# Optimization experiments

Measured on AMD Instinct MI355X. Metric: run time of the kernel, lower is better.

The kernel has to match this reference:

```python
"""Two-layer hybrid streaming encoder trunk: one inference step for two request groups sharing the same weights.

Layer i even: half-step SwiGLU -> [multi-scale causal pooling mixer (A) | differential attention with T5 bias (B)]
  as parallel head groups of one combined input projection and one output projection -> half-step SwiGLU
  -> sigmoid-gated per-layer input embedding.
Layer i odd: half-step SwiGLU -> HGRN2 gated linear recurrence with state expansion (C) -> half-step SwiGLU
  -> sigmoid-gated per-layer input embedding.
Every sub-layer is DeepNorm post-normalised: x <- LayerNorm(ALPHA * x + f(x)).
Token mixing is chunk-causal (CHUNK frames); pooling and the recurrence are per-frame causal.

Inputs
  x_prompt     (BATCH, SEQ, D_MODEL)             first SEQ frames of new streams, positions 0..SEQ-1
  x_sample     (DEC_BATCH, DEC_SEQ, D_MODEL)     next frames, positions PAST_LEN..PAST_LEN+DEC_SEQ-1
  cache_diff_k (N_EVEN, DEC_BATCH, PAST_LEN, DA_HEADS, 2*DA_HALF)   keys, [k1 | k2] per head
  cache_diff_v (N_EVEN, DEC_BATCH, PAST_LEN, DA_HEADS, DA_VDIM)
  state_pool   (N_EVEN, DEC_BATCH, POOL_HIST, POOL_WIDTH)  last 15 pooling-input rows
  state_hgrn   (N_ODD, DEC_BATCH, HG_HEADS, HG_DK, HG_DV)  recurrent matrix state
  p_prompt     (DEPTH, BATCH, SEQ, PLE_DIM), p_sample (DEPTH, DEC_BATCH, DEC_SEQ, PLE_DIM)
  weights as built in setup_inputs()
Output tuple
  y_prompt        (BATCH, SEQ, D_MODEL)
  y_sample        (DEC_BATCH, DEC_SEQ, D_MODEL)
  new_k_prompt    (N_EVEN, BATCH, SEQ, DA_HEADS, 2*DA_HALF)
  new_v_prompt    (N_EVEN, BATCH, SEQ, DA_HEADS, DA_VDIM)
  new_k_sample    (N_EVEN, DEC_BATCH, DEC_SEQ, DA_HEADS, 2*DA_HALF)
  new_v_sample    (N_EVEN, DEC_BATCH, DEC_SEQ, DA_HEADS, DA_VDIM)
  new_pool_prompt (N_EVEN, BATCH, POOL_HIST, POOL_WIDTH)
  new_pool_sample (N_EVEN, DEC_BATCH, POOL_HIST, POOL_WIDTH)
  new_hgrn_prompt (N_ODD, BATCH, HG_HEADS, HG_DK, HG_DV)
  new_hgrn_sample (N_ODD, DEC_BATCH, HG_HEADS, HG_DK, HG_DV)
"""
import math
import jax, jax.numpy as jnp
from jax import lax

D_MODEL = 2048
BATCH = 16
SEQ = 2048
DEPTH = 2
DEC_BATCH = 32
DEC_SEQ = 64
PAST_LEN = 2048

CHUNK = 64
PLE_DIM = 256
D_FF = 5632
N_EVEN = (DEPTH + 1) // 2
N_ODD = DEPTH // 2
POOL_WINDOWS = (2, 4, 8, 16)
POOL_WIDTH = D_MODEL // 4
POOL_GROUP_DIM = POOL_WIDTH // len(POOL_WINDOWS)
POOL_HIST = max(POOL_WINDOWS) - 1
DA_VDIM = 128
DA_HALF = DA_VDIM // 2
DA_WIDTH = D_MODEL - POOL_WIDTH
DA_HEADS = DA_WIDTH // DA_VDIM
N_BUCKETS = 32
MAX_DISTANCE = 128
IN_EVEN = POOL_WIDTH + 3 * DA_WIDTH
HG_DK = 128
HG_DV = 128
HG_WIDTH = D_MODEL
HG_HEADS = HG_WIDTH // HG_DK
IN_ODD = 4 * HG_WIDTH
REC_BLOCK = 16
ALPHA = (2 * DEPTH) ** 0.25
BETA = (8 * DEPTH) ** -0.25
EPS = 1e-5
NEG = -1e30


def layer_norm(x, g, b):
    xf = x.astype(jnp.float32)
    mu = jnp.mean(xf, axis=-1, keepdims=True)
    var = jnp.mean(jnp.square(xf - mu), axis=-1, keepdims=True)
    y = (xf - mu) * lax.rsqrt(var + EPS) * g.astype(jnp.float32) + b.astype(jnp.float32)
    return y.astype(x.dtype)


def rms_norm(x, g):
    xf = x.astype(jnp.float32)
    return xf * lax.rsqrt(jnp.mean(jnp.square(xf), axis=-1, keepdims=True) + EPS) * g.astype(jnp.float32)


def swiglu(x, wg, wu, wd):
    return (jax.nn.silu(x @ wg) * (x @ wu)) @ wd


def t5_bucket(rel):
    nb = N_BUCKETS // 2
    max_exact = nb // 2
    n = jnp.abs(rel)
    nf = jnp.maximum(n, 1).astype(jnp.float32)
    large = max_exact + (jnp.log(nf / max_exact) / math.log(MAX_DISTANCE / max_exact)
                         * (nb - max_exact)).astype(jnp.int32)
    large = jnp.minimum(large, nb - 1)
    return jnp.where(rel > 0, nb, 0) + jnp.where(n < max_exact, n, large)


def pool_mixer(u, hist, start_pos, w_grp, scale):
    B, L, _ = u.shape
    full = jnp.concatenate([hist, u], axis=1).astype(jnp.float32)
    cs = jnp.cumsum(full, axis=1)
    cs = jnp.concatenate([jnp.zeros_like(cs[:, :1]), cs], axis=1)
    pos = start_pos + jnp.arange(L)
    outs = []
    for g, w in enumerate(POOL_WINDOWS):
        sl = slice(g * POOL_GROUP_DIM, (g + 1) * POOL_GROUP_DIM)
        s = cs[:, POOL_HIST + 1:POOL_HIST + 1 + L, sl] - cs[:, POOL_HIST + 1 - w:POOL_HIST + 1 - w + L, sl]
        cnt = jnp.minimum(pos + 1, w).astype(jnp.float32)[None, :, None]
        outs.append(s / cnt - full[:, POOL_HIST:, sl])
    pooled = jnp.stack(outs, axis=2)
    y = jnp.einsum('blgc,gcd->blgd', pooled, w_grp.astype(jnp.float32)).reshape(B, L, POOL_WIDTH)
    y = y * scale.astype(jnp.float32)
    return y.astype(u.dtype), full[:, -POOL_HIST:].astype(u.dtype)


def diff_attention(q1, q2, k1, k2, v, q_pos, k_pos, rel_bias, lam):
    B, Lq, H, _ = q1.shape
    bq = 128 if Lq % 128 == 0 else Lq
    nb = Lq // bq
    scale = DA_HALF ** -0.5
    k_chunk = k_pos // CHUNK

    def blocks(t):
        return t.reshape(B, nb, bq, *t.shape[2:]).swapaxes(0, 1)

    def one(args):
        qb1, qb2, qp = args
        rel = k_pos[None, :] - qp[:, None]
        bias = rel_bias[t5_bucket(rel)].transpose(2, 0, 1).astype(jnp.float32)
        mask = k_chunk[None, :] <= (qp // CHUNK)[:, None]

        def probs(qb, k):
            s = jnp.einsum('bqhd,bkhd->bhqk', qb, k).astype(jnp.float32) * scale + bias
            return jax.nn.softmax(jnp.where(mask, s, NEG), axis=-1)

        a = probs(qb1, k1) - lam * probs(qb2, k2)
        return jnp.einsum('bhqk,bkhe->bqhe', a.astype(v.dtype), v)

    o = lax.map(one, (blocks(q1), blocks(q2), q_pos.reshape(nb, bq)))
    return o.swapaxes(0, 1).reshape(B, Lq, H, v.shape[-1])


def even_mixer(x, k_cache, v_cache, pool_hist, layer_idx, w_in, w_out, pool_w, pool_scale,
               lam_q1, lam_k1, lam_q2, lam_k2, norm_g, rel_bias):
    B, L, _ = x.shape
    h = x @ w_in
    u = h[..., :POOL_WIDTH]
    q = h[..., POOL_WIDTH:POOL_WIDTH + DA_WIDTH].reshape(B, L, DA_HEADS, 2 * DA_HALF)
    k = h[..., POOL_WIDTH + DA_WIDTH:POOL_WIDTH + 2 * DA_WIDTH].reshape(B, L, DA_HEADS, 2 * DA_HALF)
    v = h[..., POOL_WIDTH + 2 * DA_WIDTH:].reshape(B, L, DA_HEADS, DA_VDIM)
    past = k_cache.shape[1]
    pool_out, new_hist = pool_mixer(u, pool_hist, past, pool_w, pool_scale)
    k_all = jnp.concatenate([k_cache, k], axis=1)
    v_all = jnp.concatenate([v_cache, v], axis=1)
    q_pos = past + jnp.arange(L, dtype=jnp.int32)
    k_pos = jnp.arange(past + L, dtype=jnp.int32)
    lam_init = 0.8 - 0.6 * math.exp(-0.3 * layer_idx)
    f32 = jnp.float32
    lam = (jnp.exp(jnp.sum(lam_q1.astype(f32) * lam_k1.astype(f32)))
           - jnp.exp(jnp.sum(lam_q2.astype(f32) * lam_k2.astype(f32))) + lam_init)
    o = diff_attention(q[..., :DA_HALF], q[..., DA_HALF:], k_all[..., :DA_HALF], k_all[..., DA_HALF:],
                       v_all, q_pos, k_pos, rel_bias, lam)
    o = (rms_norm(o, norm_g) * (1.0 - lam_init)).reshape(B, L, DA_WIDTH).astype(x.dtype)
    mix = jnp.concatenate([pool_out, o], axis=-1) @ w_out
    return mix, k, v, new_hist


def hgrn_scan(q, k, v, log_f, s0):
    B, L, H, DK = q.shape
    DV = v.shape[-1]
    blk = max(d for d in range(1, REC_BLOCK + 1) if L % d == 0)
    n = L // blk
    causal = jnp.tril(jnp.ones((blk, blk), bool))[None, :, :, None, None]

    def blocks(t):
        return t.reshape(B, n, blk, H, t.shape[-1]).swapaxes(0, 1)

    def step(S, inp):
        qc, kc, vc, gc = inp
        b = jnp.cumsum(gc, axis=1)
        o_inter = jnp.einsum('bthd,bhde->bthe', qc * jnp.exp(b), S)
        dec = jnp.exp(jnp.where(causal, b[:, :, None] - b[:, None, :], -jnp.inf))
        A = jnp.einsum('btshd,bshd->bhts', qc[:, :, None] * dec, kc)
        o_intra = jnp.einsum('bhts,bshe->bthe', A, vc)
        b_last = b[:, -1]
        S = (jnp.exp(b_last)[..., None] * S
             + jnp.einsum('bshd,bshe->bhde', kc * jnp.exp(b_last[:, None] - b), vc))
        return S, o_inter + o_intra

    S, o = lax.scan(step, s0, (blocks(q), blocks(k), blocks(v), blocks(log_f)))
    return o.swapaxes(0, 1).reshape(B, L, H, DV), S


def odd_mixer(x, s0, w_in, w_out, norm_g, lb):
    B, L, _ = x.shape
    f32 = jnp.float32
    h = (x @ w_in).reshape(B, L, 4, HG_HEADS, HG_DK)
    q = jax.nn.silu(h[:, :, 0].astype(f32))
    z = h[:, :, 1].astype(f32)
    inp = h[:, :, 2].astype(f32)
    gate = jax.nn.silu(h[:, :, 3].astype(f32))
    lb = lb.reshape(HG_HEADS, HG_DK)
    log_1mlb = jnp.log1p(-lb)
    log_f = jnp.logaddexp(jnp.log(lb), log_1mlb + jax.nn.log_sigmoid(z))
    k = jnp.exp(log_1mlb + jax.nn.log_sigmoid(-z))
    o, S = hgrn_scan(q, k, inp, log_f, s0.astype(f32))
    o = (rms_norm(o, norm_g) * gate).reshape(B, L, HG_WIDTH).astype(x.dtype)
    return o @ w_out, S.astype(x.dtype)


def trunk(x, p, k_cache, v_cache, pool_hist, hg_state, ln_g, ln_b, w_ffn_gate, w_ffn_up, w_ffn_down,
          w_ple_gate, w_ple_up, w_in_even, w_out_even, pool_w, pool_scale, lam_q1, lam_k1, lam_q2, lam_k2,
          diff_norm_g, rel_bias, w_in_odd, w_out_odd, hgrn_norm_g, lb_all):
    new_k, new_v, new_pool, new_s = [], [], [], []
    for i in range(DEPTH):
        x = layer_norm(ALPHA * x + 0.5 * swiglu(x, w_ffn_gate[i, 0], w_ffn_up[i, 0], w_ffn_down[i, 0]),
                       ln_g[i, 0], ln_b[i, 0])
        if i % 2 == 0:
            e = i // 2
            mix, k, v, ph = even_mixer(x, k_cache[e], v_cache[e], pool_hist[e], i, w_in_even[e], w_out_even[e],
                                       pool_w[e], pool_scale[e], lam_q1[e], lam_k1[e], lam_q2[e], lam_k2[e],
                                       diff_norm_g[e], rel_bias)
            new_k.append(k)
            new_v.append(v)
            new_pool.append(ph)
        else:
            o = i // 2
            mix, s = odd_mixer(x, hg_state[o], w_in_odd[o], w_out_odd[o], hgrn_norm_g[o], lb_all[i])
            new_s.append(s)
        x = layer_norm(ALPHA * x + mix, ln_g[i, 1], ln_b[i, 1])
        x = layer_norm(ALPHA * x + 0.5 * swiglu(x, w_ffn_gate[i, 1], w_ffn_up[i, 1], w_ffn_down[i, 1]),
                       ln_g[i, 2], ln_b[i, 2])
        x = x + jax.nn.sigmoid(x @ w_ple_gate[i]) * (p[i] @ w_ple_up[i])
    return x, jnp.stack(new_k), jnp.stack(new_v), jnp.stack(new_pool), jnp.stack(new_s)


def setup_inputs(seed: int = 0) -> dict:
    key = jax.random.key(seed)
    ks = iter(jax.random.split(key, 40))

    def nrm(shape, scale):
        return jax.random.normal(next(ks), shape, jnp.float32) * scale

    D = D_MODEL
    return {
        'x_prompt': nrm((BATCH, SEQ, D), 1.0),
        'x_sample': nrm((DEC_BATCH, DEC_SEQ, D), 1.0),
        'cache_diff_k': nrm((N_EVEN, DEC_BATCH, PAST_LEN, DA_HEADS, 2 * DA_HALF), 1.0),
        'cache_diff_v': nrm((N_EVEN, DEC_BATCH, PAST_LEN, DA_HEADS, DA_VDIM), 1.0),
        'state_pool': nrm((N_EVEN, DEC_BATCH, POOL_HIST, POOL_WIDTH), 1.0),
        'state_hgrn': nrm((N_ODD, DEC_BATCH, HG_HEADS, HG_DK, HG_DV), 0.5),
        'p_prompt': nrm((DEPTH, BATCH, SEQ, PLE_DIM), 1.0),
        'p_sample': nrm((DEPTH, DEC_BATCH, DEC_SEQ, PLE_DIM), 1.0),
        'ln_g': 1.0 + nrm((DEPTH, 3, D), 0.05),
        'ln_b': nrm((DEPTH, 3, D), 0.02),
        'w_ffn_gate': nrm((DEPTH, 2, D, D_FF), D ** -0.5),
        'w_ffn_up': nrm((DEPTH, 2, D, D_FF), D ** -0.5),
        'w_ffn_down': nrm((DEPTH, 2, D_FF, D), D_FF ** -0.5 * BETA),
        'w_ple_gate': nrm((DEPTH, D, D), D ** -0.5),
        'w_ple_up': nrm((DEPTH, PLE_DIM, D), PLE_DIM ** -0.5),
        'w_in_even': nrm((N_EVEN, D, IN_EVEN), D ** -0.5),
        'w_out_even': nrm((N_EVEN, POOL_WIDTH + DA_WIDTH, D), (POOL_WIDTH + DA_WIDTH) ** -0.5 * BETA),
        'pool_w': nrm((N_EVEN, len(POOL_WINDOWS), POOL_GROUP_DIM, POOL_GROUP_DIM), POOL_GROUP_DIM ** -0.5),
        'pool_scale': 1.0 + nrm((N_EVEN, POOL_WIDTH), 0.1),
        'lam_q1': nrm((N_EVEN, DA_HALF), 0.1),
        'lam_k1': nrm((N_EVEN, DA_HALF), 0.1),
        'lam_q2': nrm((N_EVEN, DA_HALF), 0.1),
        'lam_k2': nrm((N_EVEN, DA_HALF), 0.1),
        'diff_norm_g': 1.0 + nrm((N_EVEN, DA_VDIM), 0.05),
        'rel_bias': nrm((N_BUCKETS, DA_HEADS), 0.5),
        'w_in_odd': nrm((N_ODD, D, IN_ODD), D ** -0.5),
        'w_out_odd': nrm((N_ODD, HG_WIDTH, D), HG_WIDTH ** -0.5 * BETA),
        'hgrn_norm_g': 1.0 + nrm((N_ODD, HG_DV), 0.05),
        'hgrn_lb_logits': nrm((DEPTH, HG_WIDTH), 0.5),
    }


def reference(x_prompt, x_sample, cache_diff_k, cache_diff_v, state_pool, state_hgrn, p_prompt, p_sample,
              ln_g, ln_b, w_ffn_gate, w_ffn_up, w_ffn_down, w_ple_gate, w_ple_up, w_in_even, w_out_even,
              pool_w, pool_scale, lam_q1, lam_k1, lam_q2, lam_k2, diff_norm_g, rel_bias, w_in_odd, w_out_odd,
              hgrn_norm_g, hgrn_lb_logits):
    lbp = jax.nn.softmax(hgrn_lb_logits.astype(jnp.float32), axis=0)
    lb_all = jnp.cumsum(lbp, axis=0) - lbp[0]
    weights = (ln_g, ln_b, w_ffn_gate, w_ffn_up, w_ffn_down, w_ple_gate, w_ple_up, w_in_even, w_out_even,
               pool_w, pool_scale, lam_q1, lam_k1, lam_q2, lam_k2, diff_norm_g, rel_bias, w_in_odd, w_out_odd,
               hgrn_norm_g, lb_all)
    B = x_prompt.shape[0]
    dt = x_prompt.dtype
    empty_k = jnp.zeros((N_EVEN, B, 0, DA_HEADS, 2 * DA_HALF), dt)
    empty_v = jnp.zeros((N_EVEN, B, 0, DA_HEADS, DA_VDIM), dt)
    zero_pool = jnp.zeros((N_EVEN, B, POOL_HIST, POOL_WIDTH), dt)
    zero_s = jnp.zeros((N_ODD, B, HG_HEADS, HG_DK, HG_DV), dt)
    y_prompt, k_p, v_p, pool_p, s_p = trunk(x_prompt, p_prompt, empty_k, empty_v, zero_pool, zero_s, *weights)
    y_sample, k_s, v_s, pool_s, s_s = trunk(x_sample, p_sample, cache_diff_k, cache_diff_v, state_pool,
                                            state_hgrn, *weights)
    return (y_prompt, y_sample, k_p, v_p, k_s, v_s, pool_p, pool_s, s_p, s_s)
```

## Files before the change

kernel.hip:

```cpp
#include <hip/hip_runtime.h>
#include <cstdio>
#include <cstdint>

#ifndef MK_ONE_LAUNCH
#define MK_ONE_LAUNCH 1
#endif

#ifndef REP_P0
#define REP_P0 1
#endif
#ifndef REP_UP
#define REP_UP 1
#endif
#ifndef REP_ATT
#define REP_ATT 1
#endif
#ifndef REP_POOL
#define REP_POOL 1
#endif
#ifndef REP_HG
#define REP_HG 1
#endif
#ifndef REP_LN
#define REP_LN 1
#endif
#ifndef REP_DN
#define REP_DN 1
#endif
#ifndef REP_INE
#define REP_INE 1
#endif
#define LAS __attribute__((address_space(3)))
#define GAS __attribute__((address_space(1)))
typedef unsigned short bf16_t;
typedef short bf16x8 __attribute__((ext_vector_type(8)));
typedef short s16x4 __attribute__((ext_vector_type(4)));
typedef float f32x2 __attribute__((ext_vector_type(2)));
typedef float f32x4 __attribute__((ext_vector_type(4)));
typedef float f32x16 __attribute__((ext_vector_type(16)));
typedef unsigned u32x2 __attribute__((ext_vector_type(2)));
typedef unsigned u32x4 __attribute__((ext_vector_type(4)));

constexpr int D = 2048, FF = 5632, MP = 32768, MS = 2048, M = MP + MS, SEQ = 2048, DSEQ = 64, NB_P = 16, NB_S = 32, PAST = 2048;
constexpr int PLE = 256, POOLW = 512, DAW = 1536, NH = 12, HD = 128, IN_EVEN = 5120, IN_ODD = 8192, HGH = 16;
constexpr float ALPHA = 1.4142135623730951f, LN_EPS = 1e-5f, LOG2E = 1.4426950408889634f;
constexpr float QSCALE = 0.125f * LOG2E;
constexpr float LAM_INIT = 0.2f;

constexpr size_t MiB = 1u << 20;
constexpr size_t WS_CTL = 0, CTL_ZERO_BYTES = 1 * MiB;
constexpr size_t WS_TAB = 1 * MiB;
constexpr size_t TAB_BIAS = 0;
constexpr size_t TAB_LB = 16384;
constexpr size_t TAB_PWT = 65536;
constexpr size_t WS_WGU = 2 * MiB;
constexpr size_t WS_WD = WS_WGU + 176 * MiB;
constexpr size_t WS_WINE = WS_WD + 88 * MiB;
constexpr size_t WS_WOUTE = WS_WINE + 20 * MiB;
constexpr size_t WS_WINO = WS_WOUTE + 8 * MiB;
constexpr size_t WS_WOUTO = WS_WINO + 32 * MiB;
constexpr size_t WS_WPG = WS_WOUTO + 8 * MiB;
constexpr size_t WS_WPU = WS_WPG + 16 * MiB;
constexpr size_t WS_X = WS_WPU + 2 * MiB;
constexpr size_t WS_XB = WS_X + 272 * MiB;
constexpr size_t WS_PB = WS_XB + 136 * MiB;
constexpr size_t WS_R = WS_PB + 34 * MiB;
constexpr size_t WS_H = WS_R;
constexpr size_t WS_PU = WS_R;
constexpr size_t WS_U = WS_R;
constexpr size_t WS_QB = WS_U + 68 * MiB;
constexpr size_t WS_KB = WS_QB + 102 * MiB;
constexpr size_t WS_VB = WS_KB + 96 * MiB;
constexpr size_t WS_MIX = WS_R + 816 * MiB;
constexpr size_t WS_QE = WS_R;
constexpr size_t WS_KI = WS_QE + 136 * MiB;
constexpr size_t WS_VV = WS_KI + 136 * MiB;
constexpr size_t WS_GG = WS_VV + 136 * MiB;
constexpr size_t WS_KD = WS_GG + 136 * MiB;
constexpr size_t WS_EB = WS_KD + 136 * MiB;
static_assert(WS_EB + 17 * MiB <= WS_MIX && WS_VB + 96 * MiB <= WS_MIX && WS_H + 374 * MiB <= WS_MIX, "overlay map");
constexpr size_t WS_Z = WS_R + 374 * MiB;
constexpr size_t WS_END = WS_MIX + 136 * MiB;

constexpr int CW_BAR = 4096;
constexpr int CW_QATT = 64;

constexpr int LDS_BYTES = 147456;
constexpr int LDS_ATAB = 131072;
constexpr int LDS_MISC = 139264;

__device__ __forceinline__ unsigned cvt_pk_bf16(float lo, float hi) { unsigned r; asm volatile("v_cvt_pk_bf16_f32 %0, %1, %2" : "=v"(r) : "v"(lo), "v"(hi)); return r; }
__device__ __forceinline__ float bf2f(unsigned short b) { return __builtin_bit_cast(float, (unsigned)b << 16); }
__device__ __forceinline__ float bflo(unsigned w) { return __builtin_bit_cast(float, w << 16); }
__device__ __forceinline__ float bfhi(unsigned w) { return __builtin_bit_cast(float, w & 0xffff0000u); }
__device__ __forceinline__ float fast_exp2(float x) { return __builtin_amdgcn_exp2f(x); }
__device__ __forceinline__ float fast_rcp(float x) { return __builtin_amdgcn_rcpf(x); }
__device__ __forceinline__ float sigmoidf_(float x) { return fast_rcp(1.f + fast_exp2(-x * LOG2E)); }
__device__ __forceinline__ float wave_sum(float v) {
#pragma unroll
    for (int o = 1; o < 64; o <<= 1) v += __shfl_xor(v, o);
    return v;
}
#define LDS_WAIT() asm volatile("s_waitcnt lgkmcnt(0)" ::: "memory")
#define VM_WAIT() asm volatile("s_waitcnt vmcnt(0)" ::: "memory")

namespace pg8 {
constexpr int BM = 256, BK = 64, HALF = 128, HTB = HALF * BK * 2, STAGE_BYTES = 8 * HTB, NXCD = 8, WGM = 8;
__host__ __device__ __forceinline__ int lds_byte(int r, int c) { const int st = (r >> 4) * 2 + (c >> 5), rr = r & 15, cc = c & 31, ob = rr * 64 + cc * 2; return st * 1024 + (ob ^ (((ob >> 9) & 1) << 5)); }
__host__ __device__ __forceinline__ void stage_rc(int b, int& R, int& C) { const int st = b / 1024, sb = b % 1024, swz = sb ^ (((sb >> 9) & 1) << 5); R = (st >> 1) * 16 + swz / 64; C = (st & 1) * 32 + (swz % 64) / 2; }
__host__ __device__ __forceinline__ int perm32(int rho) { const int n = rho >> 4, i = rho & 15; return 8 * (i >> 2) + 4 * n + (i & 3); }
struct Unit { int pm, pn; };
struct Gemm { const bf16_t* A; const bf16_t* Bt; int M, N, K; };
struct StaticOrder {
    int nM, nN, nwg, G, c;
    __host__ __device__ void init(int M_, int N_, int G_, int c_) { nM = M_ / BM; nN = N_ / BM; nwg = nM * nN; G = G_; c = c_; }
    __host__ __device__ bool next(int i, Unit& u) const {
        const long L = (long)i * G + c; if (L >= nwg) return false;
        int wgid = (int)L; { const int q = nwg / NXCD, r = nwg % NXCD, xcd = wgid % NXCD, off = wgid / NXCD; wgid = (xcd < r ? xcd * (q + 1) : r * (q + 1) + (xcd - r) * q) + off; }
        const int nig = WGM * nN, gid = wgid / nig, fm = gid * WGM, gsz = (nM - fm) < WGM ? (nM - fm) : WGM;
        u.pm = fm + ((wgid % nig) % gsz); u.pn = (wgid % nig) / gsz; return true;
    }
    __device__ __forceinline__ void a_ready(const Unit&) const {}
    __device__ __forceinline__ void done(const Unit&) const {}
};

template <class Epi, class Sched, bool ALIGN_EPI = false, bool SP2 = false>
__device__ __forceinline__ void gemm_phase(LAS unsigned char* lds, const Gemm g, const Sched& S, const Epi& E) {
    int tid = threadIdx.x; asm volatile("" : "+v"(tid));
    const int wid = __builtin_amdgcn_readfirstlane(tid >> 6), lane = tid & 63, wr = wid >> 2, wc = wid & 3, fr = lane & 15, fq = lane >> 4;
    int K = g.K; asm volatile("" : "+s"(K));
    const int nt = K / BK;
    unsigned voffA[2], voffB[2];
#pragma unroll
    for (int i = 0; i < 2; ++i) { int R, C; stage_rc(tid * 16 + i * 8192, R, C); const int Rb = Epi::PERM ? ((R & ~31) + perm32(R & 31)) : R;
        voffA[i] = (unsigned)(R * K + C) * 2u; voffB[i] = (unsigned)(Rb * K + C) * 2u; }
    const size_t kstep = (size_t)(BK * 2);
    const size_t hstep = (size_t)HALF * K * 2;
    const size_t tstep = 2 * hstep;
    const unsigned ldsw = (unsigned)wid * 1024u;
    const int aoff = lds_byte(wr * 64 + fr, fq * 8), boff = lds_byte(wc * 32 + fr, fq * 8);
#define PG8_SA(b, h) (((b) * 2 + (h)) * HTB)
#define PG8_SB(b, h) ((4 + (b) * 2 + (h)) * HTB)
#define PG8_STAGE(bufoff, gbase, voff) do { _Pragma("unroll") for (int _i = 0; _i < 2; ++_i) \
        __builtin_amdgcn_global_load_lds((const unsigned*)((const char*)(gbase) + (voff)[_i]), (LAS unsigned*)(lds + (bufoff) + ldsw + _i * 8192), 16, 0, 0); } while (0)
#define PG8_LDA(dst, b, h) do { _Pragma("unroll") for (int m = 0; m < 4; ++m) _Pragma("unroll") for (int k = 0; k < 2; ++k) dst[m][k] = *(const LAS bf16x8*)(lds + PG8_SA(b, h) + aoff + m * 2048 + k * 1024); } while (0)
#define PG8_LDB(dst, b, h) do { _Pragma("unroll") for (int n = 0; n < 2; ++n) _Pragma("unroll") for (int k = 0; k < 2; ++k) dst[n][k] = *(const LAS bf16x8*)(lds + PG8_SB(b, h) + boff + n * 2048 + k * 1024); } while (0)
#define PG8_MMA(ai, bj, At, Bt) do { __builtin_amdgcn_s_setprio(1); _Pragma("unroll") for (int m = 0; m < 4; ++m) _Pragma("unroll") for (int n = 0; n < 2; ++n) _Pragma("unroll") for (int k = 0; k < 2; ++k) \
        acc[ai][bj][m][n] = __builtin_amdgcn_mfma_f32_16x16x32_bf16(Bt[n][k], At[m][k], acc[ai][bj][m][n], 0, 0, 0); __builtin_amdgcn_s_setprio(0); } while (0)
#define PG8_WAIT_V(n) asm volatile("s_waitcnt vmcnt(" #n ")" ::: "memory")
#define PG8_WAIT_L(n) asm volatile("s_waitcnt lgkmcnt(" #n ")" ::: "memory")
#define PG8_BAR __builtin_amdgcn_s_barrier()
#define PG8_SCHED __builtin_amdgcn_sched_barrier(0)
    Unit cur, nxt; int ui = 0;
    if (!S.next(0, cur)) return;
    f32x4 acc[2][2][4][2];
#pragma unroll
    for (int a = 0; a < 2; ++a)
#pragma unroll
        for (int b = 0; b < 2; ++b)
#pragma unroll
            for (int m = 0; m < 4; ++m)
#pragma unroll
                for (int n = 0; n < 2; ++n) acc[a][b][m][n] = (f32x4){0.f, 0.f, 0.f, 0.f};
    bf16x8 At[4][2], B0[2][2], B1[2][2];
    const char* cA = (const char*)g.A + (size_t)cur.pm * tstep; const char* cB = (const char*)g.Bt + (size_t)cur.pn * tstep;
    S.a_ready(cur);
    if constexpr (SP2) {
        PG8_STAGE(PG8_SB(0, 0), cB, voffB); PG8_STAGE(PG8_SB(0, 1), cB + hstep, voffB); PG8_STAGE(PG8_SA(0, 0), cA, voffA); PG8_STAGE(PG8_SA(0, 1), cA + hstep, voffA);
        if (wr == 1) PG8_BAR;
        PG8_WAIT_V(2); PG8_BAR;
        PG8_STAGE(PG8_SB(1, 0), cB + kstep, voffB); PG8_STAGE(PG8_SA(1, 0), cA + kstep, voffA); PG8_STAGE(PG8_SB(1, 1), cB + hstep + kstep, voffB);
        PG8_WAIT_V(6); PG8_BAR;
    } else {
        PG8_STAGE(PG8_SB(0, 0), cB, voffB); PG8_STAGE(PG8_SA(0, 0), cA, voffA); PG8_STAGE(PG8_SB(0, 1), cB + hstep, voffB); PG8_STAGE(PG8_SA(0, 1), cA + hstep, voffA);
        if (wr == 1) PG8_BAR;
        PG8_WAIT_V(4); PG8_BAR;
        PG8_STAGE(PG8_SB(1, 0), cB + kstep, voffB); PG8_STAGE(PG8_SA(1, 0), cA + kstep, voffA); PG8_STAGE(PG8_SB(1, 1), cB + hstep + kstep, voffB);
        PG8_WAIT_V(6); PG8_BAR;
    }
    for (;;) {
        const bool has_next = S.next(ui + 1, nxt);
        const char* nA = has_next ? (const char*)g.A + (size_t)nxt.pm * tstep : cA; const char* nB = has_next ? (const char*)g.Bt + (size_t)nxt.pn * tstep : cB;
        for (int t = 0; t < nt; t += 2) {
            const bool last = (t == nt - 2);
            const char* a1 = cA + (size_t)(t + 1) * kstep;
            const char* a2 = last ? nA : cA + (size_t)(t + 2) * kstep; const char* b2 = last ? nB : cB + (size_t)(t + 2) * kstep;
            const char* a3 = a2 + kstep; const char* b3 = b2 + kstep;
            if (last && has_next) S.a_ready(nxt);
            if constexpr (SP2) {
            PG8_LDB(B0, 0, 0); PG8_LDB(B1, 0, 1); PG8_SCHED; PG8_LDA(At, 0, 0); PG8_STAGE(PG8_SA(1, 1), a1 + hstep, voffA);
            PG8_WAIT_V(8); PG8_WAIT_L(0); PG8_BAR; PG8_MMA(0, 0, At, B0); PG8_MMA(0, 1, At, B1); PG8_BAR; PG8_SCHED;
            PG8_LDA(At, 0, 1); PG8_STAGE(PG8_SB(0, 0), b2, voffB); PG8_STAGE(PG8_SB(0, 1), b2 + hstep, voffB); PG8_STAGE(PG8_SA(0, 0), a2, voffA);
            PG8_WAIT_V(8); PG8_WAIT_L(0); PG8_BAR; PG8_MMA(1, 0, At, B0); PG8_MMA(1, 1, At, B1); PG8_BAR; PG8_SCHED;
            PG8_LDB(B0, 1, 0); PG8_LDB(B1, 1, 1); PG8_SCHED; PG8_LDA(At, 1, 0); PG8_STAGE(PG8_SA(0, 1), a2 + hstep, voffA);
            PG8_WAIT_V(8); PG8_WAIT_L(0); PG8_BAR; PG8_MMA(0, 0, At, B0); PG8_MMA(0, 1, At, B1); PG8_BAR; PG8_SCHED;
            PG8_LDA(At, 1, 1); PG8_STAGE(PG8_SB(1, 0), b3, voffB); PG8_STAGE(PG8_SB(1, 1), b3 + hstep, voffB); PG8_STAGE(PG8_SA(1, 0), a3, voffA);
            PG8_WAIT_V(8); PG8_WAIT_L(0); PG8_BAR; PG8_MMA(1, 0, At, B0); PG8_MMA(1, 1, At, B1); PG8_BAR; PG8_SCHED;
            } else {
            PG8_LDB(B0, 0, 0); PG8_SCHED; PG8_LDA(At, 0, 0); PG8_STAGE(PG8_SA(1, 1), a1 + hstep, voffA);
            PG8_WAIT_L(8); PG8_BAR; PG8_WAIT_L(0); PG8_MMA(0, 0, At, B0); PG8_BAR; PG8_SCHED;
            PG8_LDB(B1, 0, 1); PG8_STAGE(PG8_SB(0, 0), b2, voffB);
            PG8_BAR; PG8_WAIT_L(0); PG8_MMA(0, 1, At, B1); PG8_BAR;
            PG8_LDA(At, 0, 1); PG8_STAGE(PG8_SA(0, 0), a2, voffA);
            PG8_BAR; PG8_WAIT_L(0); PG8_MMA(1, 0, At, B0); PG8_BAR; PG8_SCHED;
            PG8_STAGE(PG8_SB(0, 1), b2 + hstep, voffB);
            PG8_WAIT_V(6); PG8_BAR; PG8_MMA(1, 1, At, B1); PG8_BAR;
            PG8_LDB(B0, 1, 0); PG8_SCHED; PG8_LDA(At, 1, 0); PG8_STAGE(PG8_SA(0, 1), a2 + hstep, voffA);
            PG8_WAIT_L(8); PG8_BAR; PG8_WAIT_L(0); PG8_MMA(0, 0, At, B0); PG8_BAR; PG8_SCHED;
            PG8_LDB(B1, 1, 1); PG8_STAGE(PG8_SB(1, 0), b3, voffB);
            PG8_BAR; PG8_WAIT_L(0); PG8_MMA(0, 1, At, B1); PG8_BAR;
            PG8_LDA(At, 1, 1); PG8_STAGE(PG8_SA(1, 0), a3, voffA);
            PG8_BAR; PG8_WAIT_L(0); PG8_MMA(1, 0, At, B0); PG8_BAR; PG8_SCHED;
            PG8_STAGE(PG8_SB(1, 1), b3 + hstep, voffB);
            PG8_WAIT_V(6); PG8_BAR; PG8_MMA(1, 1, At, B1); PG8_BAR;
            }
        }
        if constexpr (ALIGN_EPI) { if (wr == 0) PG8_BAR; }
        E(acc, cur, wr, wc, fr, fq); S.done(cur);
        if (!has_next) break;
#pragma unroll
        for (int a = 0; a < 2; ++a)
#pragma unroll
            for (int b = 0; b < 2; ++b)
#pragma unroll
                for (int m = 0; m < 4; ++m)
#pragma unroll
                    for (int n = 0; n < 2; ++n) acc[a][b][m][n] = (f32x4){0.f, 0.f, 0.f, 0.f};
        cur = nxt; cA = nA; cB = nB; ++ui;
        if constexpr (ALIGN_EPI) { if (wr == 1) PG8_BAR; }
    }
    PG8_WAIT_V(0);
    if constexpr (!ALIGN_EPI) { if (wr == 0) PG8_BAR; }
    PG8_BAR;
#undef PG8_SA
#undef PG8_SB
#undef PG8_STAGE
#undef PG8_LDA
#undef PG8_LDB
#undef PG8_MMA
#undef PG8_WAIT_V
#undef PG8_WAIT_L
#undef PG8_BAR
#undef PG8_SCHED
}

typedef const f32x4 (&AccRef)[2][2][4][2];
__device__ __forceinline__ u32x4 pack8(f32x4 a, f32x4 b) { u32x4 w; w.x = cvt_pk_bf16(a[0], a[1]); w.y = cvt_pk_bf16(a[2], a[3]); w.z = cvt_pk_bf16(b[0], b[1]); w.w = cvt_pk_bf16(b[2], b[3]); return w; }
__device__ __forceinline__ f32x4 silu4(f32x4 g) { f32x4 r;
#pragma unroll
    for (int i = 0; i < 4; ++i) r[i] = g[i] * fast_rcp(1.f + fast_exp2(-g[i] * LOG2E));
    return r; }

struct EpiFfnUp { static constexpr bool PERM = true;
    bf16_t* H;
    __device__ __forceinline__ void operator()(AccRef acc, const Unit& u, int wr, int wc, int fr, int fq) const {
        const int row0 = u.pm * BM + wr * 64 + fr, col0 = u.pn * HALF + wc * 32 + 8 * fq;
#pragma unroll
        for (int ai = 0; ai < 2; ++ai)
#pragma unroll
            for (int m = 0; m < 4; ++m) { bf16_t* p = H + (size_t)(row0 + ai * HALF + m * 16) * FF + col0;
                const f32x4 h0 = silu4(acc[ai][0][m][0]) * acc[ai][1][m][0], h1 = silu4(acc[ai][0][m][1]) * acc[ai][1][m][1];
                *(u32x4*)p = pack8(h0, h1); }
    }
};
struct EpiResid { static constexpr bool PERM = true;
    const float* xs0; const float* xs1; float* Z; float alpha, beta;
    __device__ __forceinline__ void operator()(AccRef acc, const Unit& u, int wr, int wc, int fr, int fq) const {
        const int row0 = u.pm * BM + wr * 64 + fr, col0 = u.pn * BM + wc * 32 + 8 * fq;
        const float* xs = (u.pm < MP / BM) ? xs0 : xs1 - (size_t)MP * D;
#pragma unroll
        for (int ai = 0; ai < 2; ++ai)
#pragma unroll
            for (int m = 0; m < 4; ++m) { const size_t off = (size_t)(row0 + ai * HALF + m * 16) * D + col0;
#pragma unroll
                for (int bj = 0; bj < 2; ++bj) { const f32x4 x0 = *(const f32x4*)(xs + off + bj * HALF), x1 = *(const f32x4*)(xs + off + bj * HALF + 4);
                    *(f32x4*)(Z + off + bj * HALF) = x0 * alpha + acc[ai][bj][m][0] * beta; *(f32x4*)(Z + off + bj * HALF + 4) = x1 * alpha + acc[ai][bj][m][1] * beta; } }
    }
};
struct EpiInEven { static constexpr bool PERM = true;
    float* U; bf16_t* QB; bf16_t* KB; bf16_t* VB; float* nk0; float* nk1; float* nv0; float* nv1;
    __device__ __forceinline__ void operator()(AccRef acc, const Unit& u, int wr, int wc, int fr, int fq) const {
        const int row0 = u.pm * BM + wr * 64 + fr, cin = wc * 32 + 8 * fq; const bool prompt = u.pm < MP / BM;
        if (u.pn < 2) {
            const int col0 = u.pn * BM + cin;
#pragma unroll
            for (int ai = 0; ai < 2; ++ai)
#pragma unroll
                for (int m = 0; m < 4; ++m) { float* p = U + (size_t)(row0 + ai * HALF + m * 16) * POOLW + col0;
#pragma unroll
                    for (int bj = 0; bj < 2; ++bj) { *(f32x4*)(p + bj * HALF) = acc[ai][bj][m][0]; *(f32x4*)(p + bj * HALF + 4) = acc[ai][bj][m][1]; } }
        } else if (u.pn < 8) {
            const int col0 = (u.pn - 2) * BM + cin;
#pragma unroll
            for (int ai = 0; ai < 2; ++ai)
#pragma unroll
                for (int m = 0; m < 4; ++m) { bf16_t* p = QB + (size_t)(row0 + ai * HALF + m * 16) * DAW + col0;
#pragma unroll
                    for (int bj = 0; bj < 2; ++bj) *(u32x4*)(p + bj * HALF) = pack8(acc[ai][bj][m][0] * QSCALE, acc[ai][bj][m][1] * QSCALE); }
        } else {
            const bool isk = u.pn < 14; const int col0 = (u.pn - (isk ? 8 : 14)) * BM + cin;
            float* o32 = isk ? (prompt ? nk0 : nk1 - (size_t)MP * DAW) : (prompt ? nv0 : nv1 - (size_t)MP * DAW);
            bf16_t* o16 = isk ? KB : VB;
#pragma unroll
            for (int ai = 0; ai < 2; ++ai)
#pragma unroll
                for (int m = 0; m < 4; ++m) { const size_t off = (size_t)(row0 + ai * HALF + m * 16) * DAW + col0;
#pragma unroll
                    for (int bj = 0; bj < 2; ++bj) { *(f32x4*)(o32 + off + bj * HALF) = acc[ai][bj][m][0]; *(f32x4*)(o32 + off + bj * HALF + 4) = acc[ai][bj][m][1];
                        if (prompt) *(u32x4*)(o16 + off + bj * HALF) = pack8(acc[ai][bj][m][0], acc[ai][bj][m][1]); } }
        }
    }
};
__device__ __forceinline__ float scan16(float x) {
#define DPP_SHR(v, n) __builtin_bit_cast(float, __builtin_amdgcn_update_dpp(0, __builtin_bit_cast(int, v), 0x110 + (n), 0xf, 0xf, true))
    x += DPP_SHR(x, 1); x += DPP_SHR(x, 2); x += DPP_SHR(x, 4); x += DPP_SHR(x, 8);
#undef DPP_SHR
    return x; }
struct EpiInOdd { static constexpr bool PERM = true;
    unsigned char* wsb; const float* lbv;
    __device__ __forceinline__ void operator()(AccRef acc, const Unit& u, int wr, int wc, int fr, int fq) const {
        const int row0 = u.pm * BM + wr * 64 + fr, cb = (u.pn >> 1) * HALF + wc * 32 + 8 * fq;
#define AT(T, base, boff) ((T*)(wsb + (size_t)(unsigned)((base) + (boff))))
        if ((u.pn & 1) == 0) {
            const f32x4 lb0 = *(const f32x4*)(lbv + cb), lb1 = *(const f32x4*)(lbv + cb + 4);
            const int l15 = (int)((threadIdx.x & 48u) | 15u);
#pragma unroll
            for (int ai = 0; ai < 2; ++ai)
#pragma unroll
                for (int m = 0; m < 4; ++m) { const int row = row0 + ai * HALF + m * 16; const unsigned off = ((unsigned)row * D + cb) * 2u;
                    f32x4 qe[2], ki[2], kd[2]; float* e = AT(float, (unsigned)WS_EB, ((unsigned)(row >> 4) * D + cb) * 4u);
#pragma unroll
                    for (int n = 0; n < 2; ++n)
#pragma unroll
                        for (int i = 0; i < 4; ++i) { const float q = acc[ai][0][m][n][i], z = acc[ai][1][m][n][i], lb = n ? lb1[i] : lb0[i];
                            const float sg = fast_rcp(1.f + fast_exp2(-z * LOG2E)); const float f = lb + (1.f - lb) * sg, kk = (1.f - lb) * (1.f - sg);
                            const float b = scan16(__builtin_amdgcn_logf(f)); const float bl = __shfl(b, l15, 64);
                            qe[n][i] = q * fast_rcp(1.f + fast_exp2(-q * LOG2E)) * fast_exp2(b); ki[n][i] = kk * fast_exp2(-b); kd[n][i] = kk * fast_exp2(bl - b);
                            if (fr == 15) e[4 * n + i] = fast_exp2(b); }
                    *AT(u32x4, (unsigned)WS_QE, off) = pack8(qe[0], qe[1]); *AT(u32x4, (unsigned)WS_KI, off) = pack8(ki[0], ki[1]); *AT(u32x4, (unsigned)WS_KD, off) = pack8(kd[0], kd[1]);
                    __builtin_amdgcn_sched_barrier(0); }
        } else {
#pragma unroll
            for (int ai = 0; ai < 2; ++ai)
#pragma unroll
                for (int m = 0; m < 4; ++m) { const unsigned off = ((unsigned)(row0 + ai * HALF + m * 16) * D + cb) * 2u;
                    *AT(u32x4, (unsigned)WS_VV, off) = pack8(acc[ai][0][m][0], acc[ai][0][m][1]); *AT(u32x4, (unsigned)WS_GG, off) = pack8(silu4(acc[ai][1][m][0]), silu4(acc[ai][1][m][1])); }
        }
#undef AT
    }
};
struct EpiBf16 { static constexpr bool PERM = true;
    bf16_t* O; int ldc;
    __device__ __forceinline__ void operator()(AccRef acc, const Unit& u, int wr, int wc, int fr, int fq) const {
        const int row0 = u.pm * BM + wr * 64 + fr, col0 = u.pn * BM + wc * 32 + 8 * fq;
#pragma unroll
        for (int ai = 0; ai < 2; ++ai)
#pragma unroll
            for (int m = 0; m < 4; ++m) { bf16_t* p = O + (size_t)(row0 + ai * HALF + m * 16) * ldc + col0;
#pragma unroll
                for (int bj = 0; bj < 2; ++bj) *(u32x4*)(p + bj * HALF) = pack8(acc[ai][bj][m][0], acc[ai][bj][m][1]); }
    }
};
struct EpiPle { static constexpr bool PERM = true;
    float* X; bf16_t* XB; const bf16_t* PU; float* y0; float* y1; int last;
    __device__ __forceinline__ void operator()(AccRef acc, const Unit& u, int wr, int wc, int fr, int fq) const {
        const int row0 = u.pm * BM + wr * 64 + fr, col0 = u.pn * BM + wc * 32 + 8 * fq;
        float* yo = (u.pm < MP / BM) ? y0 : y1 - (size_t)MP * D;
#pragma unroll
        for (int ai = 0; ai < 2; ++ai)
#pragma unroll
            for (int m = 0; m < 4; ++m) { const size_t off = (size_t)(row0 + ai * HALF + m * 16) * D + col0;
#pragma unroll
                for (int bj = 0; bj < 2; ++bj) { const size_t o = off + bj * HALF;
                    const f32x4 x0 = *(const f32x4*)(X + o), x1 = *(const f32x4*)(X + o + 4); const u32x4 pw = *(const u32x4*)(PU + o);
                    const f32x4 p0 = {bflo(pw.x), bfhi(pw.x), bflo(pw.y), bfhi(pw.y)}, p1 = {bflo(pw.z), bfhi(pw.z), bflo(pw.w), bfhi(pw.w)};
                    f32x4 r0, r1;
#pragma unroll
                    for (int i = 0; i < 4; ++i) { r0[i] = x0[i] + sigmoidf_(acc[ai][bj][m][0][i]) * p0[i]; r1[i] = x1[i] + sigmoidf_(acc[ai][bj][m][1][i]) * p1[i]; }
                    if (last) { *(f32x4*)(yo + o) = r0; *(f32x4*)(yo + o + 4) = r1; }
                    else { *(f32x4*)(X + o) = r0; *(f32x4*)(X + o + 4) = r1; *(u32x4*)(XB + o) = pack8(r0, r1); } } }
    }
};
}

#define XB_TMO      128
#define XB_XCNT(j)  (256  + 64 * (j))
#define XB_XSUB(j)  (1280 + 64 * (j))
#define XB_XGEN(j)  (2304 + 64 * (j))
#define XB_TOP      3328
#define XB_TOPGEN   3392
#define XCD_BAR_WORDS 3456
#define XB_SPIN_CAP (1u << 18)
__device__ __forceinline__ unsigned xb_ld(unsigned* p)              { return __hip_atomic_load(p, __ATOMIC_RELAXED, __HIP_MEMORY_SCOPE_AGENT); }
__device__ __forceinline__ unsigned xb_add(unsigned* p, unsigned v) { return __hip_atomic_fetch_add(p, v, __ATOMIC_RELAXED, __HIP_MEMORY_SCOPE_AGENT); }
__device__ __forceinline__ unsigned xb_xcc_id() { return (unsigned)__builtin_amdgcn_s_getreg((3 << 11) | 20) & 0xFu; }
#define XB_SPIN(cond, bar) do { unsigned _sp = 0; while (cond) { __builtin_amdgcn_s_sleep(1); \
    if ((++_sp & 255u) == 0u) { if (xb_ld(&(bar)[XB_TMO])) break; if (_sp > XB_SPIN_CAP) { atomicAdd(&(bar)[XB_TMO], 1u); break; } } } } while (0)
struct XcdBarrier { unsigned* bar; unsigned x; volatile LAS unsigned* st; };
__device__ __forceinline__ XcdBarrier xcd_barrier_post(unsigned* bar, volatile LAS unsigned* st) {
    XcdBarrier b; b.bar = bar; b.x = xb_xcc_id(); b.st = st;
    if (threadIdx.x == 0) (void)xb_add(&bar[XB_XCNT(b.x)], 1u);
    return b;
}
__device__ __forceinline__ void xcd_barrier_complete(unsigned* bar, unsigned x, unsigned& nloc, unsigned& nx) {
    const unsigned G = gridDim.x * gridDim.y * gridDim.z;
    unsigned sum, cnt, mine, sp = 0u;
    for (;;) {
        sum = 0u; cnt = 0u; mine = 0u;
#pragma unroll
        for (unsigned j = 0; j < 16; ++j) { const unsigned c = xb_ld(&bar[XB_XCNT(j)]); sum += c; cnt += (c > 0u) ? 1u : 0u; mine = (j == x) ? c : mine; }
        if (sum == G) break;
        __builtin_amdgcn_s_sleep(1);
        if ((++sp & 255u) == 0u) { if (xb_ld(&bar[XB_TMO])) break; if (sp > XB_SPIN_CAP) { atomicAdd(&bar[XB_TMO], 1u); break; } }
    }
    nloc = mine > 0u ? mine : 1u; nx = cnt > 0u ? cnt : 1u;
}
__device__ __forceinline__ void xcd_barrier(const XcdBarrier& b) {
    asm volatile("s_waitcnt vmcnt(0)" ::: "memory");
    __syncthreads();
    if (threadIdx.x == 0) {
        unsigned* bar = b.bar;
        __builtin_amdgcn_s_waitcnt(0);
        unsigned nloc = b.st[0], nx = b.st[1];
        if (nloc == 0u) { xcd_barrier_complete(bar, b.x, nloc, nx); b.st[0] = nloc; b.st[1] = nx; }
        const unsigned old = xb_add(&bar[XB_XSUB(b.x)], 1u);
        const unsigned gen = old / nloc;
        if (old + 1u == (gen + 1u) * nloc) {
            __builtin_amdgcn_fence(__ATOMIC_RELEASE, "agent");
            asm volatile("s_waitcnt vmcnt(0)" ::: "memory");
            const unsigned og = xb_add(&bar[XB_TOP], 1u);
            const unsigned tg = og / nx;
            if (og + 1u == (tg + 1u) * nx) xb_add(&bar[XB_TOPGEN], 1u);
            else XB_SPIN(xb_ld(&bar[XB_TOPGEN]) == tg, bar);
            __builtin_amdgcn_fence(__ATOMIC_ACQUIRE, "agent");
            xb_add(&bar[XB_XGEN(b.x)], 1u);
            asm volatile("s_waitcnt vmcnt(0)" ::: "memory");
        } else {
            XB_SPIN(xb_ld(&bar[XB_XGEN(b.x)]) == gen, bar);
            __builtin_amdgcn_fence(__ATOMIC_ACQUIRE, "agent");
            asm volatile("s_waitcnt vmcnt(0)" ::: "memory");
        }
    }
    __syncthreads();
}

struct Args { const float* in[29]; float* out; unsigned char* ws; int ph_lo, ph_hi; };
enum { I_XP = 0, I_XS, I_CK, I_CV, I_SPOOL, I_SHG, I_PP, I_PS, I_LNG, I_LNB, I_WG, I_WU, I_WD, I_WPG, I_WPU, I_WINE, I_WOUTE, I_POOLW, I_POOLS,
       I_LQ1, I_LK1, I_LQ2, I_LK2, I_DNG, I_RELB, I_WINO, I_WOUTO, I_HNG, I_LBL };
constexpr size_t O_YP = 0, O_YS = O_YP + (size_t)MP * D, O_KP = O_YS + (size_t)MS * D, O_VP = O_KP + (size_t)MP * DAW, O_KS = O_VP + (size_t)MP * DAW, O_VS = O_KS + (size_t)MS * DAW,
                 O_PLP = O_VS + (size_t)MS * DAW, O_PLS = O_PLP + (size_t)NB_P * 15 * POOLW, O_HGP = O_PLS + (size_t)NB_S * 15 * POOLW, O_HGS = O_HGP + (size_t)NB_P * HGH * 128 * 128,
                 O_END = O_HGS + (size_t)NB_S * HGH * 128 * 128;

__device__ __forceinline__ void tr_item(const float* W, int K, int N, bf16_t* WT, int k0, int n0, int drow0, LAS float* scr, int lane) {
#pragma unroll 8
    for (int i = 0; i < 32; ++i) { const int kk = 2 * i + (lane >> 5); scr[kk * 33 + (lane & 31)] = W[(size_t)(k0 + kk) * N + n0 + (lane & 31)]; }
    LDS_WAIT(); asm volatile("" ::: "memory");
    const int c = lane & 7;
#pragma unroll
    for (int j = 0; j < 4; ++j) { const int n = (lane >> 3) + 8 * j; const LAS float* s = scr + (8 * c) * 33 + n;
        u32x4 o; o.x = cvt_pk_bf16(s[0 * 33], s[1 * 33]); o.y = cvt_pk_bf16(s[2 * 33], s[3 * 33]); o.z = cvt_pk_bf16(s[4 * 33], s[5 * 33]); o.w = cvt_pk_bf16(s[6 * 33], s[7 * 33]);
        *(u32x4*)(WT + (size_t)(drow0 + n) * K + k0 + 8 * c) = o; }
    LDS_WAIT(); asm volatile("" ::: "memory");
}
__device__ __forceinline__ void tr_matrix_item(const float* W, int K, int N, bf16_t* WT, int kind, int item, LAS float* scr, int lane) {
    const int nblk = N / 32, kb = item / nblk, nb = item % nblk, n0 = 32 * nb;
    const int drow0 = kind == 0 ? n0 : kind == 3 ? (512 * ((n0 & 2047) >> 7) + ((n0 >> 11) >> 1) * 256 + ((n0 >> 11) & 1) * 128 + (n0 & 127))
                                   : (256 * (n0 >> 7) + (n0 & 127) + (kind == 2 ? 128 : 0));
    tr_item(W, K, N, WT, 64 * kb, n0, drow0, scr, lane);
}
__device__ __forceinline__ int t5_bucket(int rel) {
    const int n = rel < 0 ? -rel : rel; int b;
    if (n < 8) b = n; else { b = 8 + (n >= 12) + (n >= 16) + (n >= 23) + (n >= 32) + (n >= 46) + (n >= 64) + (n >= 91); }
    return b + (rel > 0 ? 16 : 0);
}
__device__ __forceinline__ void p0_prologue(const Args& a, LAS unsigned char* lds, int vcu, int NGW) {
    int tid = threadIdx.x; asm volatile("" : "+v"(tid)); const int lane = tid & 63, wave = __builtin_amdgcn_readfirstlane(tid >> 6);
    const int gw = vcu * 8 + wave;
    unsigned char* ws = a.ws;
    LAS float* scr = (LAS float*)(lds + wave * 16384);
    constexpr int I_GU = (D / 64) * (FF / 32), I_DN = (FF / 64) * (D / 32), I_INE = (D / 64) * (IN_EVEN / 32), I_SQ = (D / 64) * (D / 32), I_INO = (D / 64) * (IN_ODD / 32), I_PU = (PLE / 64) * (D / 32);
    constexpr int NITEMS = 4 * (2 * I_GU + I_DN) + I_INE + I_SQ + I_INO + I_SQ + 2 * I_SQ + 2 * I_PU;
    constexpr int I_FFN = 2 * I_GU + I_DN;
    for (int it = gw; it < NITEMS; it += NGW) {
        int r = it;
        if (r < 4 * I_FFN) { const int s = r / I_FFN; r -= s * I_FFN;
            bf16_t* wgu = (bf16_t*)(ws + WS_WGU) + (size_t)s * 2 * FF * D; bf16_t* wd = (bf16_t*)(ws + WS_WD) + (size_t)s * D * FF;
            if (r < I_GU) tr_matrix_item(a.in[I_WG] + (size_t)s * D * FF, D, FF, wgu, 1, r, scr, lane);
            else if (r < 2 * I_GU) tr_matrix_item(a.in[I_WU] + (size_t)s * D * FF, D, FF, wgu, 2, r - I_GU, scr, lane);
            else tr_matrix_item(a.in[I_WD] + (size_t)s * FF * D, FF, D, wd, 0, r - 2 * I_GU, scr, lane);
            continue; }
        r -= 4 * I_FFN;
        if (r < I_INE) { tr_matrix_item(a.in[I_WINE], D, IN_EVEN, (bf16_t*)(ws + WS_WINE), 0, r, scr, lane); continue; } r -= I_INE;
        if (r < I_SQ) { tr_matrix_item(a.in[I_WOUTE], D, D, (bf16_t*)(ws + WS_WOUTE), 0, r, scr, lane); continue; } r -= I_SQ;
        if (r < I_INO) { tr_matrix_item(a.in[I_WINO], D, IN_ODD, (bf16_t*)(ws + WS_WINO), 3, r, scr, lane); continue; } r -= I_INO;
        if (r < I_SQ) { tr_matrix_item(a.in[I_WOUTO], D, D, (bf16_t*)(ws + WS_WOUTO), 0, r, scr, lane); continue; } r -= I_SQ;
        if (r < I_SQ) { tr_matrix_item(a.in[I_WPG], D, D, (bf16_t*)(ws + WS_WPG), 0, r, scr, lane); continue; } r -= I_SQ;
        if (r < I_SQ) { tr_matrix_item(a.in[I_WPG] + (size_t)D * D, D, D, (bf16_t*)(ws + WS_WPG) + (size_t)D * D, 0, r, scr, lane); continue; } r -= I_SQ;
        if (r < I_PU) { tr_matrix_item(a.in[I_WPU], PLE, D, (bf16_t*)(ws + WS_WPU), 0, r, scr, lane); continue; } r -= I_PU;
        tr_matrix_item(a.in[I_WPU] + (size_t)PLE * D, PLE, D, (bf16_t*)(ws + WS_WPU) + (size_t)D * PLE, 0, r, scr, lane);
    }
    { const size_t gt = (size_t)gw * 64 + lane, GT = (size_t)NGW * 64; bf16_t* XB = (bf16_t*)(ws + WS_XB);
      for (size_t i = gt; i < (size_t)M * D / 8; i += GT) { const size_t e = i * 8; const float* src = e < (size_t)MP * D ? a.in[I_XP] + e : a.in[I_XS] + (e - (size_t)MP * D);
          const f32x4 v0 = *(const f32x4*)src, v1 = *(const f32x4*)(src + 4); *(u32x4*)(XB + e) = pg8::pack8(v0, v1); }
      bf16_t* PB = (bf16_t*)(ws + WS_PB);
      for (size_t i = gt; i < (size_t)2 * M * PLE / 8; i += GT) { const size_t e = i * 8; const int l = (int)(e / ((size_t)M * PLE)); const size_t r = e - (size_t)l * M * PLE;
          const float* src = r < (size_t)MP * PLE ? a.in[I_PP] + (size_t)l * MP * PLE + r : a.in[I_PS] + (size_t)l * MS * PLE + (r - (size_t)MP * PLE);
          const f32x4 v0 = *(const f32x4*)src, v1 = *(const f32x4*)(src + 4); *(u32x4*)(PB + e) = pg8::pack8(v0, v1); }
      float* tb = (float*)(ws + WS_TAB + TAB_BIAS);
      for (size_t i = gt; i < (size_t)NH * 256; i += GT) { const int h = (int)(i >> 8), idx = (int)(i & 255); const int rel = idx - 191;
          const float* rb = a.in[I_RELB]; tb[i] = idx < 255 ? (rb[t5_bucket(rel) * NH + h] - rb[15 * NH + h]) * LOG2E : 0.f; }
      float* lbv = (float*)(ws + WS_TAB + TAB_LB);
      for (size_t i = gt; i < (size_t)D; i += GT) { const float l0 = a.in[I_LBL][i], l1 = a.in[I_LBL][D + i]; const float mx = fmaxf(l0, l1), e0 = __expf(l0 - mx), e1 = __expf(l1 - mx); lbv[i] = e1 / (e0 + e1); }
      bf16_t* pwt = (bf16_t*)(ws + WS_TAB + TAB_PWT);
      for (size_t i = gt; i < (size_t)4 * 128 * 128; i += GT) { const int g = (int)(i >> 14), n = (int)((i >> 7) & 127), k = (int)(i & 127);
          pwt[i] = (bf16_t)(cvt_pk_bf16(a.in[I_POOLW][((size_t)g * 128 + k) * 128 + n], 0.f) & 0xffffu); }
    }
}

__device__ __forceinline__ void ln_phase(const float* Z, float* X, bf16_t* XB, const float* g, const float* b, int vcu, int NGW) {
    int tid = threadIdx.x; asm volatile("" : "+v"(tid)); const int lane = tid & 63, wave = __builtin_amdgcn_readfirstlane(tid >> 6);
    const int gw = vcu * 8 + wave;
    f32x4 gv[8], bv[8];
#pragma unroll
    for (int j = 0; j < 8; ++j) { gv[j] = *(const f32x4*)(g + (j * 64 + lane) * 4); bv[j] = *(const f32x4*)(b + (j * 64 + lane) * 4); }
    for (int row = gw; row < M; row += NGW) {
        float* xr = X + (size_t)row * D; const float* zr = Z + (size_t)row * D; f32x4 v[8]; float s = 0.f;
#pragma unroll
        for (int j = 0; j < 8; ++j) { v[j] = *(const f32x4*)(zr + (j * 64 + lane) * 4); s += (v[j][0] + v[j][1]) + (v[j][2] + v[j][3]); }
        const float mean = wave_sum(s) * (1.f / D); float s2 = 0.f;
#pragma unroll
        for (int j = 0; j < 8; ++j) { v[j] = v[j] - mean; s2 += (v[j][0] * v[j][0] + v[j][1] * v[j][1]) + (v[j][2] * v[j][2] + v[j][3] * v[j][3]); }
        const float rstd = 1.f / sqrtf(wave_sum(s2) * (1.f / D) + LN_EPS);
        bf16_t* xb = XB + (size_t)row * D;
#pragma unroll
        for (int j = 0; j < 8; ++j) { const f32x4 o = v[j] * rstd * gv[j] + bv[j]; *(f32x4*)(xr + (j * 64 + lane) * 4) = o;
            u32x2 w; w.x = cvt_pk_bf16(o[0], o[1]); w.y = cvt_pk_bf16(o[2], o[3]); *(u32x2*)(xb + (j * 64 + lane) * 4) = w; }
    }
}

#define KSWZ(row, colB) ((row) * 256 + ((colB) ^ (((row) & 7) << 4)))
__device__ __forceinline__ int crow(int r, int hi) { return (r & 3) + 8 * (r >> 2) + 4 * hi; }
__device__ __forceinline__ void pool_phase(const Args& a, LAS unsigned char* lds) {
    int tid = threadIdx.x; asm volatile("" : "+v"(tid)); const int lane = tid & 63, wave = __builtin_amdgcn_readfirstlane(tid >> 6);
    const float* U = (const float*)(a.ws + WS_U); bf16_t* MIX = (bf16_t*)(a.ws + WS_MIX); const bf16_t* pwt = (const bf16_t*)(a.ws + WS_TAB + TAB_PWT);
    LAS float* full = (LAS float*)lds;
    LAS unsigned char* pa = lds + 40960;
    const int r32 = lane & 31, hi = lane >> 5;
    for (int unit = blockIdx.x; unit < (M / 64) * 4; unit += gridDim.x) {
        const int rb = unit >> 2, g = unit & 3, r0 = rb * 64; const bool smp = r0 >= MP;
        const int t0 = smp ? 0 : (r0 & (SEQ - 1)); const int bs = smp ? (r0 - MP) / DSEQ : 0;
        for (int p = tid; p < 79 * 32; p += 512) { const int i = p >> 5, c4 = (p & 31) * 4; const int t = t0 - 15 + i; f32x4 v = {0.f, 0.f, 0.f, 0.f};
            if (t >= 0) v = *(const f32x4*)(U + (size_t)(r0 - 15 + i) * POOLW + g * 128 + c4);
            else if (smp) v = *(const f32x4*)(a.in[I_SPOOL] + ((size_t)bs * 15 + (15 + t)) * POOLW + g * 128 + c4);
            *(LAS f32x4*)(full + i * 128 + c4) = v; }
        __syncthreads();
        { const int c = tid & 127, rq = tid >> 7, w = 2 << g;
          for (int tt = rq * 16; tt < rq * 16 + 16; ++tt) { float s = 0.f;
              for (int j = 0; j < w; ++j) s += full[(15 + tt - j) * 128 + c];
              const int cnt = smp ? w : ((t0 + tt + 1) < w ? (t0 + tt + 1) : w);
              const float pv = s / (float)cnt - full[(15 + tt) * 128 + c];
              *(LAS bf16_t*)(pa + KSWZ(tt, c * 2)) = (bf16_t)(cvt_pk_bf16(pv, 0.f) & 0xffffu); } }
        __syncthreads();
        { const int rt = wave >> 2, ct = wave & 3; f32x16 acc = {};
#pragma unroll
          for (int s = 0; s < 8; ++s) { const bf16x8 af = *(const LAS bf16x8*)(pa + KSWZ(32 * rt + r32, (16 * s + 8 * hi) * 2));
              const bf16x8 bfr = *(const bf16x8*)(pwt + ((size_t)g * 128 + 32 * ct + r32) * 128 + 16 * s + 8 * hi);
              acc = __builtin_amdgcn_mfma_f32_32x32x16_bf16(af, bfr, acc, 0, 0, 0); }
          const int n = g * 128 + 32 * ct + r32; const float sc = a.in[I_POOLS][n];
#pragma unroll
          for (int r = 0; r < 16; ++r) { const int row = r0 + 32 * rt + crow(r, hi); MIX[(size_t)row * D + n] = (bf16_t)(cvt_pk_bf16(acc[r] * sc, 0.f) & 0xffffu); } }
        __syncthreads();
    }
    { float* op = a.out + O_PLP; float* os = a.out + O_PLS;
      for (int i = blockIdx.x * 512 + tid; i < NB_P * 15 * POOLW; i += gridDim.x * 512) { const int c = i & 511, j = (i >> 9) % 15, b = i / (15 * POOLW); op[i] = U[((size_t)b * SEQ + SEQ - 15 + j) * POOLW + c]; }
      for (int i = blockIdx.x * 512 + tid; i < NB_S * 15 * POOLW; i += gridDim.x * 512) { const int c = i & 511, j = (i >> 9) % 15, b = i / (15 * POOLW); os[i] = U[((size_t)MP + (size_t)b * DSEQ + DSEQ - 15 + j) * POOLW + c]; } }
}

namespace att {
__device__ __forceinline__ int v_st(int k, int c) { const int kk = (k & ~0xC) | ((k & 4) << 1) | ((k & 8) >> 1); return ((kk >> 3) * 4 + (c >> 5)) * 512 + ((kk & 7) * 32 + (c & 31)) * 2; }
__device__ __forceinline__ int v_rd_base(int lane) { return ((lane & 3) << 3) | (((lane >> 2) & 3) << 6) | (((lane >> 4) & 1) << 5) | (((lane >> 5) & 1) << 8); }
constexpr int v_rd_off(int d0, int ks, int half) { return d0 * 512 + ks * 4096 + half * 2048; }
template <int OFF> __device__ __forceinline__ s16x4 tr_read(unsigned vb) { s16x4 r; asm volatile("ds_read_b64_tr_b16 %0, %1 offset:%2" : "=&v"(r) : "v"(vb), "i"(OFF) : "memory"); return r; }
template <int D0, int H> __device__ __forceinline__ void pv_half(f32x16& od, unsigned vb, bf16x8 pa0, bf16x8 pa1) {
    const s16x4 l0 = tr_read<v_rd_off(D0, 2 * H, 0)>(vb), h0 = tr_read<v_rd_off(D0, 2 * H, 1)>(vb), l1 = tr_read<v_rd_off(D0, 2 * H + 1, 0)>(vb), h1 = tr_read<v_rd_off(D0, 2 * H + 1, 1)>(vb);
    asm volatile("s_waitcnt lgkmcnt(0)" ::: "memory"); __builtin_amdgcn_sched_barrier(0);
#define PK(L, H_) (bf16x8){L[0], L[1], L[2], L[3], H_[0], H_[1], H_[2], H_[3]}
    od = __builtin_amdgcn_mfma_f32_32x32x16_bf16(pa0, PK(l0, h0), od, 0, 0, 0);
    od = __builtin_amdgcn_mfma_f32_32x32x16_bf16(pa1, PK(l1, h1), od, 0, 0, 0);
#undef PK
}
__device__ __forceinline__ u32x4 ld_bf8(const bf16_t* p) { return *(const u32x4*)p; }
__device__ __forceinline__ u32x4 ld_f8(const float* p) { const f32x4 a = *(const f32x4*)p, b = *(const f32x4*)(p + 4); return pg8::pack8(a, b); }

__device__ __forceinline__ void scores_h(f32x16& a, f32x16& b, const LAS unsigned char* Ks, int krow, const bf16x8* qr, int hi, bool near, const LAS float* tb, int idx) {
    a = (f32x16){}; b = (f32x16){};
#pragma unroll
    for (int d0 = 0; d0 < 4; ++d0) { const bf16x8 k0 = *(const LAS bf16x8*)(Ks + KSWZ(krow, (d0 * 16 + hi * 8) * 2)); a = __builtin_amdgcn_mfma_f32_32x32x16_bf16(k0, qr[d0], a, 0, 0, 0); }
#pragma unroll
    for (int d0 = 4; d0 < 8; ++d0) { const bf16x8 k0 = *(const LAS bf16x8*)(Ks + KSWZ(krow, (d0 * 16 + hi * 8) * 2)); b = __builtin_amdgcn_mfma_f32_32x32x16_bf16(k0, qr[d0], b, 0, 0, 0); }
    if (near) {
#pragma unroll
        for (int r = 0; r < 16; ++r) { const float v0 = tb[idx + (r & 3) + 8 * (r >> 2)]; a[r] += v0; b[r] += v0; }
    }
}
__device__ __forceinline__ float xhalf_max(float v) { auto rr = __builtin_amdgcn_permlane32_swap(__float_as_uint(v), __float_as_uint(v), false, false); return fmaxf(__uint_as_float(rr[0]), __uint_as_float(rr[1])); }
__device__ __forceinline__ float xhalf_sum(float v) { auto rr = __builtin_amdgcn_permlane32_swap(__float_as_uint(v), __float_as_uint(v), false, false); return __uint_as_float(rr[0]) + __uint_as_float(rr[1]); }
__device__ __forceinline__ void stat_update(float& m, float& l, const f32x16& x) {
    float mx = x[0];
#pragma unroll
    for (int r = 1; r < 16; ++r) mx = fmaxf(mx, x[r]);
    mx = xhalf_max(mx); const float mn = fmaxf(m, mx); float s = 0.f;
#pragma unroll
    for (int r = 0; r < 16; ++r) s += fast_exp2(x[r] - mn);
    l = l * fast_exp2(m - mn) + s; m = mn;
}
#define PK4(P, BASE, OUT) do { unsigned a0_ = cvt_pk_bf16(P[BASE + 0], P[BASE + 1]), a1_ = cvt_pk_bf16(P[BASE + 2], P[BASE + 3]);   \
    unsigned b0_ = cvt_pk_bf16(P[BASE + 4], P[BASE + 5]), b1_ = cvt_pk_bf16(P[BASE + 6], P[BASE + 7]);                              \
    auto r0_ = __builtin_amdgcn_permlane32_swap(a0_, b0_, false, false); auto r1_ = __builtin_amdgcn_permlane32_swap(a1_, b1_, false, false); \
    u32x4 w_ = {r0_[0], r1_[0], r0_[1], r1_[1]}; OUT = __builtin_bit_cast(bf16x8, w_); } while (0)

template <bool SAMPLE>
__device__ __forceinline__ void attn_unit(const Args& a, LAS unsigned char* lds, int uidx, int tid_in, int wave, float lam) {
    int tid = tid_in; asm volatile("" : "+v"(tid));
    const int lane = tid & 63, r32 = lane & 31, hi = lane >> 5;
    const bf16_t* QB = (const bf16_t*)(a.ws + WS_QB); const bf16_t* KB = (const bf16_t*)(a.ws + WS_KB); const bf16_t* VB = (const bf16_t*)(a.ws + WS_VB); bf16_t* MIX = (bf16_t*)(a.ws + WS_MIX);
    LAS float* tb = (LAS float*)(lds + LDS_ATAB);
    int b, h, qb = 0, h0 = 0;
    if (SAMPLE) { b = uidx / 3; h0 = (uidx % 3) * 4; h = h0 + (wave >> 1); }
    else { const int k = uidx; qb = 7 - k / (NB_P * NH); const int bh = k % (NB_P * NH); b = bh / NH; h = bh % NH; }
    const int nsteps = SAMPLE ? 33 : qb + 1;
    const int cw = SAMPLE ? 32 : 4 * qb + (wave >> 1);
    const size_t qrow = SAMPLE ? (size_t)MP + (size_t)b * DSEQ + 32 * (wave & 1) : (size_t)b * SEQ + qb * 256 + 32 * wave;
    if (SAMPLE) { for (int i = tid; i < 1024; i += 512) tb[i] = ((const float*)(a.ws + WS_TAB + TAB_BIAS))[(h0 + (i >> 8)) * 256 + (i & 255)]; }
    else { if (tid < 256) tb[tid] = ((const float*)(a.ws + WS_TAB + TAB_BIAS))[h * 256 + tid]; }
    const LAS float* tbw = tb + (SAMPLE ? 256 * (wave >> 1) : 0);
    bf16x8 qr[8];
    { const bf16_t* qp = QB + (qrow + r32) * DAW + h * HD + hi * 8;
#pragma unroll
      for (int d0 = 0; d0 < 8; ++d0) qr[d0] = *(const bf16x8*)(qp + d0 * 16); }
    const int sr = tid >> 4, sc = (tid & 15) * 8;
    const int kst0 = KSWZ(sr, sc * 2), kst1 = KSWZ(32 + sr, sc * 2), vst0 = v_st(sr, sc), vst1 = v_st(32 + sr, sc);
    float m1 = -1e30f, l1 = 0.f, m2 = -1e30f, l2 = 0.f;
    const int jlo = SAMPLE ? (wave >> 1) : 0, jhi = SAMPLE ? (wave >> 1) : 3;
    const int idxw = -64 * cw - 32 * (wave & 1) - r32 + 191 + 4 * hi;
#define ATT_STAGE(WITHV) do { _Pragma("unroll 1") for (int j = 0; j < 4; ++j) { LAS unsigned char* Ks = lds + j * 32768; LAS unsigned char* Vs = Ks + 16384;                    \
        if (SAMPLE) { const int hh = h0 + j; const float* kp; const float* vp; size_t rs;                                                                                  \
            if (s < 32) { const size_t o_ = (((size_t)b * PAST + 64 * s + sr) * NH + hh) * HD + sc; kp = a.in[I_CK] + o_; vp = a.in[I_CV] + o_; rs = (size_t)32 * NH * HD; }        \
            else { const size_t o_ = ((size_t)b * DSEQ + sr) * DAW + hh * HD + sc; kp = a.out + O_KS + o_; vp = a.out + O_VS + o_; rs = (size_t)32 * DAW; }                      \
            { const u32x4 k0 = ld_f8(kp), k1 = ld_f8(kp + rs); *(LAS u32x4*)(Ks + kst0) = k0; *(LAS u32x4*)(Ks + kst1) = k1; }                                             \
            if (WITHV) { const u32x4 v0 = ld_f8(vp), v1 = ld_f8(vp + rs); *(LAS u32x4*)(Vs + vst0) = v0; *(LAS u32x4*)(Vs + vst1) = v1; }                                    \
        } else { const size_t o_ = ((size_t)b * SEQ + 64 * (4 * s + j) + sr) * DAW + h * HD + sc;                                                                        \
            { const u32x4 k0 = ld_bf8(KB + o_), k1 = ld_bf8(KB + o_ + (size_t)32 * DAW); *(LAS u32x4*)(Ks + kst0) = k0; *(LAS u32x4*)(Ks + kst1) = k1; }                   \
            if (WITHV) { const u32x4 v0 = ld_bf8(VB + o_), v1 = ld_bf8(VB + o_ + (size_t)32 * DAW); *(LAS u32x4*)(Vs + vst0) = v0; *(LAS u32x4*)(Vs + vst1) = v1; } } } } while (0)
#pragma unroll 1
    for (int s = 0; s < nsteps; ++s) {
        ATT_STAGE(false);
        __syncthreads();
#pragma unroll 1
        for (int j = jlo; j <= jhi; ++j) { const int t = SAMPLE ? s : 4 * s + j;
            if (t > cw) break;
            const bool near = t >= cw - 2; const LAS unsigned char* Ks = lds + j * 32768; const int idx = near ? idxw + 64 * t : 0;
#pragma unroll
            for (int hf = 0; hf < 2; ++hf) { f32x16 x, y; scores_h(x, y, Ks, 32 * hf + r32, qr, hi, near, tbw, idx + 32 * hf); stat_update(m1, l1, x); stat_update(m2, l2, y); } }
        __syncthreads();
    }
    const float il1 = fast_rcp(xhalf_sum(l1)), cl2 = lam * fast_rcp(xhalf_sum(l2));
    f32x16 o[4] = {};
#pragma unroll 1
    for (int s = 0; s < nsteps; ++s) {
        ATT_STAGE(true);
        __syncthreads();
#pragma unroll 1
        for (int j = jlo; j <= jhi; ++j) { const int t = SAMPLE ? s : 4 * s + j;
            if (t > cw) break;
            const LAS unsigned char* Ks = lds + j * 32768; const bool near = t >= cw - 2; const int idx = near ? idxw + 64 * t : 0;
            const unsigned vb = (unsigned)(size_t)(Ks + 16384) + (unsigned)v_rd_base(lane);
            { f32x16 x, y; scores_h(x, y, Ks, r32, qr, hi, near, tbw, idx);
#pragma unroll
              for (int r = 0; r < 16; ++r) x[r] = fast_exp2(x[r] - m1) * il1 - fast_exp2(y[r] - m2) * cl2;
              bf16x8 pa0, pa1; PK4(x, 0, pa0); PK4(x, 8, pa1);
              pv_half<0, 0>(o[0], vb, pa0, pa1); pv_half<1, 0>(o[1], vb, pa0, pa1); pv_half<2, 0>(o[2], vb, pa0, pa1); pv_half<3, 0>(o[3], vb, pa0, pa1); }
            { f32x16 x, y; scores_h(x, y, Ks, 32 + r32, qr, hi, near, tbw, idx + 32);
#pragma unroll
              for (int r = 0; r < 16; ++r) x[r] = fast_exp2(x[r] - m1) * il1 - fast_exp2(y[r] - m2) * cl2;
              bf16x8 pa0, pa1; PK4(x, 0, pa0); PK4(x, 8, pa1);
              pv_half<0, 1>(o[0], vb, pa0, pa1); pv_half<1, 1>(o[1], vb, pa0, pa1); pv_half<2, 1>(o[2], vb, pa0, pa1); pv_half<3, 1>(o[3], vb, pa0, pa1); } }
        __syncthreads();
    }
#undef ATT_STAGE
    float ss[16];
#pragma unroll
    for (int r = 0; r < 16; ++r) { float v = o[0][r] * o[0][r] + o[1][r] * o[1][r] + o[2][r] * o[2][r] + o[3][r] * o[3][r];
#pragma unroll
        for (int sft = 1; sft < 32; sft <<= 1) v += __shfl_xor(v, sft);
        ss[r] = (1.f - LAM_INIT) / sqrtf(v * (1.f / HD) + LN_EPS); }
    float gq[4];
#pragma unroll
    for (int d0 = 0; d0 < 4; ++d0) gq[d0] = a.in[I_DNG][32 * d0 + r32];
#pragma unroll
    for (int r = 0; r < 16; ++r) { bf16_t* op = MIX + (qrow + crow(r, hi)) * D + POOLW + h * HD + r32;
#pragma unroll
        for (int d0 = 0; d0 < 4; ++d0) op[32 * d0] = (bf16_t)(cvt_pk_bf16(o[d0][r] * ss[r] * gq[d0], 0.f) & 0xffffu); }
}
constexpr int N_SAMPLE_UNITS = NB_S * 3, N_PROMPT_UNITS = NB_P * NH * 8, N_UNITS = N_SAMPLE_UNITS + N_PROMPT_UNITS;
}

__device__ __forceinline__ void attn_phase(const Args& a, LAS unsigned char* lds, int rep) {
    int tid = threadIdx.x; asm volatile("" : "+v"(tid)); const int lane = tid & 63, wave = __builtin_amdgcn_readfirstlane(tid >> 6);
    float lam;
    { const float p1 = a.in[I_LQ1][lane] * a.in[I_LK1][lane], p2 = a.in[I_LQ2][lane] * a.in[I_LK2][lane]; lam = __expf(wave_sum(p1)) - __expf(wave_sum(p2)) + LAM_INIT; }
    unsigned* qhead = (unsigned*)(a.ws + WS_CTL) + CW_QATT + 64 * rep;
    volatile LAS unsigned* bc = (volatile LAS unsigned*)(lds + LDS_MISC + 64);
    for (;;) {
        if (tid == 0) *bc = atomicAdd(qhead, 1u);
        __syncthreads();
        const int u = (int)*bc;
        __syncthreads();
        if (u >= att::N_UNITS) break;
        if (u < att::N_SAMPLE_UNITS) att::attn_unit<true>(a, lds, u, tid, wave, lam);
        else att::attn_unit<false>(a, lds, u - att::N_SAMPLE_UNITS, tid, wave, lam);
    }
}

namespace hg {
constexpr int SLOT = 21504, NSLOT = 5, OT = NSLOT * SLOT;
__device__ __forceinline__ s16x4 trr(unsigned addr) { s16x4 r; asm volatile("ds_read_b64_tr_b16 %0, %1" : "=&v"(r) : "v"(addr) : "memory"); return r; }
#define DPP_ROR(v, n) __builtin_bit_cast(float, __builtin_amdgcn_update_dpp(0, __builtin_bit_cast(int, v), 0x120 + (n), 0xf, 0xf, false))
__device__ __forceinline__ float sum16(float x) { x += DPP_ROR(x, 8); x += DPP_ROR(x, 4); x += DPP_ROR(x, 2); x += DPP_ROR(x, 1); return x; }
#undef DPP_ROR
}
__device__ __forceinline__ void hgrn_phase(const Args& a, LAS unsigned char* lds) {
    int tid = threadIdx.x; asm volatile("" : "+v"(tid)); const int lane = tid & 63, w = __builtin_amdgcn_readfirstlane(tid >> 6);
    const int g = lane >> 4, el = lane & 15;
    unsigned srcoff[5]; int dstoff[5];
#pragma unroll
    for (int i = 0; i < 5; ++i) { const int piece = 5 * (w & 3) + i, arr = piece >> 2, rg = piece & 3, row = 4 * rg + g;
        const unsigned abase = arr == 0 ? 0u : arr == 1 ? (unsigned)(WS_KI - WS_QE) : arr == 2 ? (unsigned)(WS_KD - WS_QE) : arr == 3 ? (unsigned)(WS_VV - WS_QE) : (unsigned)(WS_GG - WS_QE);
        srcoff[i] = abase + (unsigned)row * (D * 2) + (unsigned)((el ^ row) << 4); dstoff[i] = arr * 4096 + rg * 1024; }
    const unsigned aq0 = (unsigned)(el * 256 + 8 * (g & 1)), aqx = (unsigned)(g >> 1);
    const int tk = 4 * g + (el >> 2), pp = el & 3;
    const unsigned atr = (unsigned)(tk * 256 + 8 * (pp & 1));
    const int ftok = 4 * (w & 3) + g;
    const f32x4 gn0 = *(const f32x4*)(a.in[I_HNG] + 8 * el), gn1 = *(const f32x4*)(a.in[I_HNG] + 8 * el + 4);
    for (int unit = blockIdx.x; unit < NB_P * HGH + NB_S * HGH; unit += gridDim.x) {
        const bool smp = unit >= NB_P * HGH; const int bh = smp ? unit - NB_P * HGH : unit; const int b = bh >> 4, h = bh & 15;
        const int NC = smp ? DSEQ / 16 : SEQ / 16; const size_t row0 = smp ? (size_t)MP + (size_t)b * DSEQ : (size_t)b * SEQ;
        f32x4 S[8];
        if (smp) { const float* sp = a.in[I_SHG] + (((size_t)b * HGH + h) * 128 + 4 * g) * 128 + 16 * w + el;
#pragma unroll
            for (int mt = 0; mt < 8; ++mt)
#pragma unroll
                for (int r = 0; r < 4; ++r) S[mt][r] = sp[(size_t)(16 * mt + r) * 128]; }
        else {
#pragma unroll
            for (int mt = 0; mt < 8; ++mt) S[mt] = (f32x4){0.f, 0.f, 0.f, 0.f}; }
        const unsigned char* ubase = a.ws + WS_QE + row0 * (D * 2) + (size_t)h * 256;
        const float* ebase = (const float*)(a.ws + WS_EB) + (row0 >> 4) * D + h * 128 + (lane & 31) * 4;
        bf16_t* obase = (bf16_t*)(a.ws + WS_MIX) + (row0 + ftok) * D + h * 128 + 8 * el;
        asm volatile("s_waitcnt vmcnt(0)" ::: "memory");
#pragma unroll
        for (int mt = 0; mt < 8; ++mt) asm volatile("" : "+v"(S[mt]));
#define HG_DMA(c, slotp) do { if (w < 4) { const int cc_ = (c) < NC ? (c) : NC - 1; const unsigned char* ub_ = ubase + (size_t)cc_ * (16 * D * 2);                     \
        _Pragma("unroll") for (int i_ = 0; i_ < 5; ++i_) __builtin_amdgcn_global_load_lds((const unsigned*)(ub_ + srcoff[i_]), (LAS unsigned*)((slotp) + dstoff[i_]), 16, 0, 0);     \
        if (w == 0) __builtin_amdgcn_global_load_lds((const unsigned*)(ebase + (size_t)cc_ * D), (LAS unsigned*)((slotp) + 20480), 16, 0, 0); } } while (0)
        HG_DMA(0, lds); HG_DMA(1, lds + hg::SLOT); HG_DMA(2, lds + 2 * hg::SLOT);
        int si = 0;
#pragma unroll 1
        for (int c = 0; c <= NC; ++c) {
            if (w == 0) asm volatile("s_waitcnt vmcnt(12)" ::: "memory"); else if (w < 4) asm volatile("s_waitcnt vmcnt(10)" ::: "memory");
            asm volatile("s_waitcnt lgkmcnt(0)" ::: "memory"); __builtin_amdgcn_s_barrier(); asm volatile("" ::: "memory");
            { const int s3 = si + 3 >= hg::NSLOT ? si + 3 - hg::NSLOT : si + 3; HG_DMA(c + 3, lds + s3 * hg::SLOT); }
            const LAS unsigned char* sl = lds + si * hg::SLOT; const unsigned slb = (unsigned)(size_t)sl;
            if (c < NC) {
                f32x4 oacc = {0.f, 0.f, 0.f, 0.f};
                bf16x8 qf[4];
#pragma unroll
                for (int ks = 0; ks < 4; ++ks) { const unsigned c0 = (unsigned)(4 * ks) + aqx;
                    const u32x2 lo = *(const LAS u32x2*)(sl + aq0 + (((c0) ^ (unsigned)el) << 4)), hi2 = *(const LAS u32x2*)(sl + aq0 + (((c0 + 2) ^ (unsigned)el) << 4));
                    u32x4 qv = {lo.x, lo.y, hi2.x, hi2.y}; qf[ks] = __builtin_bit_cast(bf16x8, qv);
                    u32x4 sv = {cvt_pk_bf16(S[2 * ks][0], S[2 * ks][1]), cvt_pk_bf16(S[2 * ks][2], S[2 * ks][3]), cvt_pk_bf16(S[2 * ks + 1][0], S[2 * ks + 1][1]), cvt_pk_bf16(S[2 * ks + 1][2], S[2 * ks + 1][3])};
                    oacc = __builtin_amdgcn_mfma_f32_16x16x32_bf16(qf[ks], __builtin_bit_cast(bf16x8, sv), oacc, 0, 0, 0); }
                f32x4 at = {0.f, 0.f, 0.f, 0.f};
#pragma unroll
                for (int ks = 0; ks < 4; ++ks) { const unsigned c0 = (unsigned)(4 * ks) + aqx;
                    const u32x2 lo = *(const LAS u32x2*)(sl + 4096 + aq0 + (((c0) ^ (unsigned)el) << 4)), hi2 = *(const LAS u32x2*)(sl + 4096 + aq0 + (((c0 + 2) ^ (unsigned)el) << 4));
                    u32x4 kv = {lo.x, lo.y, hi2.x, hi2.y};
                    at = __builtin_amdgcn_mfma_f32_16x16x32_bf16(__builtin_bit_cast(bf16x8, kv), qf[ks], at, 0, 0, 0); }
#pragma unroll
                for (int r = 0; r < 4; ++r) at[r] = (4 * g + r <= el) ? at[r] : 0.f;
                const s16x4 vt = hg::trr(slb + 12288 + atr + ((((unsigned)(2 * w) + (unsigned)(pp >> 1)) ^ (unsigned)tk) << 4));
                s16x4 kt[8];
#pragma unroll
                for (int mt = 0; mt < 8; ++mt) kt[mt] = hg::trr(slb + 8192 + atr + ((((unsigned)(2 * mt) + (unsigned)(pp >> 1)) ^ (unsigned)tk) << 4));
                asm volatile("s_waitcnt lgkmcnt(0)" ::: "memory"); __builtin_amdgcn_sched_barrier(0);
                const bf16x8 vfr = {vt[0], vt[1], vt[2], vt[3], 0, 0, 0, 0};
                { u32x4 av = {cvt_pk_bf16(at[0], at[1]), cvt_pk_bf16(at[2], at[3]), 0u, 0u};
                  oacc = __builtin_amdgcn_mfma_f32_16x16x32_bf16(__builtin_bit_cast(bf16x8, av), vfr, oacc, 0, 0, 0); }
#pragma unroll
                for (int mt = 0; mt < 8; ++mt) { const f32x4 e4 = *(const LAS f32x4*)(sl + 20480 + (16 * mt + 4 * g) * 4);
                    const bf16x8 kfr = {kt[mt][0], kt[mt][1], kt[mt][2], kt[mt][3], 0, 0, 0, 0};
                    S[mt] = __builtin_amdgcn_mfma_f32_16x16x32_bf16(kfr, vfr, S[mt] * e4, 0, 0, 0); }
                LAS float* ot = (LAS float*)(lds + hg::OT + (c & 1) * 8192) + (4 * g) * 128 + 16 * w + el;
#pragma unroll
                for (int r = 0; r < 4; ++r) ot[r * 128] = oacc[r];
            }
            if (w >= 4 && c > 0) {
                const int sp = si == 0 ? hg::NSLOT - 1 : si - 1;
                const LAS float* ot = (const LAS float*)(lds + hg::OT + ((c - 1) & 1) * 8192) + ftok * 128 + 8 * el;
                const f32x4 o0 = *(const LAS f32x4*)ot, o1 = *(const LAS f32x4*)(ot + 4);
                const u32x4 gw = *(const LAS u32x4*)(lds + sp * hg::SLOT + 16384 + ftok * 256 + ((el ^ ftok) << 4));
                float ssq = (o0[0] * o0[0] + o0[1] * o0[1]) + (o0[2] * o0[2] + o0[3] * o0[3]) + (o1[0] * o1[0] + o1[1] * o1[1]) + (o1[2] * o1[2] + o1[3] * o1[3]);
                ssq = hg::sum16(ssq); const float rstd = 1.f / sqrtf(ssq * (1.f / 128) + LN_EPS);
                const f32x4 g0 = {bflo(gw.x), bfhi(gw.x), bflo(gw.y), bfhi(gw.y)}, g1 = {bflo(gw.z), bfhi(gw.z), bflo(gw.w), bfhi(gw.w)};
                *(u32x4*)(obase + (size_t)(16 * (c - 1)) * D) = pg8::pack8(o0 * rstd * gn0 * g0, o1 * rstd * gn1 * g1);
            }
            si = si + 1 >= hg::NSLOT ? 0 : si + 1;
        }
#undef HG_DMA
        asm volatile("s_waitcnt vmcnt(0)" ::: "memory");
        { float* sp = a.out + (smp ? O_HGS : O_HGP) + (((size_t)b * HGH + h) * 128 + 4 * g) * 128 + 16 * w + el;
#pragma unroll
          for (int mt = 0; mt < 8; ++mt)
#pragma unroll
              for (int r = 0; r < 4; ++r) sp[(size_t)(16 * mt + r) * 128] = S[mt][r]; }
        asm volatile("s_waitcnt vmcnt(0) lgkmcnt(0)" ::: "memory"); __builtin_amdgcn_s_barrier(); asm volatile("" ::: "memory");
    }
}

constexpr int N_PHASES = 25;
__global__ void __launch_bounds__(512, 2) fwd(Args a) {
    extern __shared__ __attribute__((aligned(16))) unsigned char lds_raw[];
    LAS unsigned char* lds = (LAS unsigned char*)lds_raw;
    const int tid = threadIdx.x;
    const int G = gridDim.x; const int vcu = (G % 8 == 0) ? ((int)blockIdx.x % 8) * (G / 8) + (int)blockIdx.x / 8 : (int)blockIdx.x;
    const int NGW = G * 8;
    for (int u = tid; u < 64; u += 512) ((LAS unsigned*)(lds + LDS_MISC))[u] = 0u;
    __syncthreads();
#if MK_ONE_LAUNCH
    XcdBarrier bar = xcd_barrier_post((unsigned*)(a.ws + WS_CTL) + CW_BAR, (volatile LAS unsigned*)(lds + LDS_MISC + 32));
#define GRID_BAR() xcd_barrier(bar)
#else
#define GRID_BAR() do {} while (0)
#endif
    const int lo = a.ph_lo, hi = a.ph_hi;
#ifndef PHASE_MASK
#define PHASE_MASK 0xFFFF
#endif
#define KIND(n) (((PHASE_MASK) >> (n)) & 1)
#define IN(k) (lo <= (k) && (k) < hi)
#define SEAM(k) do { if (IN(k) && IN((k) + 1)) GRID_BAR(); } while (0)
#define WSP(T, off) ((T*)(wsp_() + (off)))
    auto wsp_ = [&]() -> unsigned char* { unsigned char* p_ = a.ws; asm volatile("" : "+s"(p_)); return p_; };
#define X WSP(float, WS_X)
#define XB WSP(bf16_t, WS_XB)
#define H WSP(bf16_t, WS_H)
#define MIX WSP(bf16_t, WS_MIX)
#define PU WSP(bf16_t, WS_PU)
#define Zb WSP(float, WS_Z)

    if (KIND(0) && IN(0)) { for (int rep = 0; rep < REP_P0; ++rep) p0_prologue(a, lds, vcu, NGW); } SEAM(0);

#pragma unroll
    for (int l = 0; l < 2; ++l) {
        const int pb = 1 + 12 * l;
        const float* lng = a.in[I_LNG] + (size_t)l * 3 * D; const float* lnb = a.in[I_LNB] + (size_t)l * 3 * D;
#pragma unroll
        for (int j = 0; j < 2; ++j) {
            const int p = pb + 7 * j; const int s = 2 * l + j;
            if (KIND(1) && IN(p)) { pg8::Gemm g{(l == 1 && j == 0) ? MIX : XB  , (const bf16_t*)(wsp_() + WS_WGU) + (size_t)s * 2 * FF * D, M, 2 * FF, D}; pg8::StaticOrder S; S.init(M, 2 * FF, G, (int)blockIdx.x);
                pg8::EpiFfnUp E{H}; for (int rep = 0; rep < REP_UP; ++rep) pg8::gemm_phase<pg8::EpiFfnUp, pg8::StaticOrder, true, true>(lds, g, S, E); }
            SEAM(p);
            if (KIND(2) && IN(p + 1)) { pg8::Gemm g{H, (const bf16_t*)(wsp_() + WS_WD) + (size_t)s * D * FF, M, D, FF}; pg8::StaticOrder S; S.init(M, D, G, (int)blockIdx.x);
                const bool first = (l == 0 && j == 0);
                pg8::EpiResid E{first ? a.in[I_XP] : X, first ? a.in[I_XS] : X + (size_t)MP * D, Zb, ALPHA, 0.5f};
                for (int rep = 0; rep < REP_DN; ++rep) pg8::gemm_phase<pg8::EpiResid, pg8::StaticOrder, true, true>(lds, g, S, E); }
            SEAM(p + 1);
            if (KIND(3) && IN(p + 2)) for (int rep = 0; rep < REP_LN; ++rep) ln_phase(Zb, X, XB, lng + (size_t)(2 * j) * D, lnb + (size_t)(2 * j) * D, vcu, NGW);
            SEAM(p + 2);
            if (j == 0) {
                if (l == 0) {
                    if (KIND(4) && IN(pb + 3)) { pg8::Gemm g{XB, (const bf16_t*)(wsp_() + WS_WINE), M, IN_EVEN, D}; pg8::StaticOrder S; S.init(M, IN_EVEN, G, (int)blockIdx.x);
                        pg8::EpiInEven E{(float*)(wsp_() + WS_U), (bf16_t*)(wsp_() + WS_QB), (bf16_t*)(wsp_() + WS_KB), (bf16_t*)(wsp_() + WS_VB), a.out + O_KP, a.out + O_KS, a.out + O_VP, a.out + O_VS};
                        for (int rep = 0; rep < REP_INE; ++rep) pg8::gemm_phase<pg8::EpiInEven, pg8::StaticOrder, true, true>(lds, g, S, E); }
                    SEAM(pb + 3);
                    if (IN(pb + 4)) { if (KIND(5)) for (int rep = 0; rep < REP_ATT; ++rep) attn_phase(a, lds, rep); if (KIND(6)) for (int rep = 0; rep < REP_POOL; ++rep) pool_phase(a, lds); }
                    SEAM(pb + 4);
                } else {
                    if (KIND(7) && IN(pb + 3)) { pg8::Gemm g{XB, (const bf16_t*)(wsp_() + WS_WINO), M, IN_ODD, D}; pg8::StaticOrder S; S.init(M, IN_ODD, G, (int)blockIdx.x);
                        pg8::EpiInOdd E{wsp_(), (const float*)(wsp_() + WS_TAB + TAB_LB)};
                        pg8::gemm_phase<pg8::EpiInOdd, pg8::StaticOrder, true, true>(lds, g, S, E); }
                    SEAM(pb + 3);
                    if (KIND(8) && IN(pb + 4)) for (int rep = 0; rep < REP_HG; ++rep) hgrn_phase(a, lds);
                    SEAM(pb + 4);
                }
                if (KIND(9) && IN(pb + 5)) { pg8::Gemm g{MIX, (const bf16_t*)(wsp_() + (l == 0 ? WS_WOUTE : WS_WOUTO)), M, D, D}; pg8::StaticOrder S; S.init(M, D, G, (int)blockIdx.x);
                    pg8::EpiResid E{X, X + (size_t)MP * D, Zb, ALPHA, 1.0f};
                    pg8::gemm_phase<pg8::EpiResid, pg8::StaticOrder, true, true>(lds, g, S, E); }
                SEAM(pb + 5);
                if (KIND(3) && IN(pb + 6)) for (int rep = 0; rep < REP_LN; ++rep) ln_phase(Zb, X, XB, lng + (size_t)1 * D, lnb + (size_t)1 * D, vcu, NGW);
                SEAM(pb + 6);
            }
        }
        if (KIND(10) && IN(pb + 10)) { pg8::Gemm g{(const bf16_t*)(wsp_() + WS_PB) + (size_t)l * M * PLE, (const bf16_t*)(wsp_() + WS_WPU) + (size_t)l * D * PLE, M, D, PLE}; pg8::StaticOrder S; S.init(M, D, G, (int)blockIdx.x);
            pg8::EpiBf16 E{PU, D}; pg8::gemm_phase<pg8::EpiBf16, pg8::StaticOrder, true, true>(lds, g, S, E); }
        SEAM(pb + 10);
        if (KIND(11) && IN(pb + 11)) { pg8::Gemm g{XB, (const bf16_t*)(wsp_() + WS_WPG) + (size_t)l * D * D, M, D, D}; pg8::StaticOrder S; S.init(M, D, G, (int)blockIdx.x);
            pg8::EpiPle E{X, MIX, PU, a.out + O_YP, a.out + O_YS, l == 1 ? 1 : 0};
            pg8::gemm_phase<pg8::EpiPle, pg8::StaticOrder, true, true>(lds, g, S, E); }
        SEAM(pb + 11);
    }
#undef IN
#undef SEAM
#undef X
#undef XB
#undef H
#undef MIX
#undef PU
#undef Zb
#undef WSP
}

extern "C" void kernel_launch(void* const* d_in, const int* in_sizes, int n_in, void* d_out, int out_size, void* d_ws, size_t ws_size, hipStream_t stream) {
    static int grid = 0;
    if (grid == 0) {
        if (n_in != 29 || (size_t)out_size != O_END || ws_size < WS_END) { fprintf(stderr, "kernel_launch: shape mismatch: n_in %d out %d (want %zu) ws %zu (want >= %zu)\n", n_in, out_size, (size_t)O_END, ws_size, (size_t)WS_END); grid = -1; return; }
        int dev = 0, cus = 0, per_cu = 0;
        if (hipGetDevice(&dev) != hipSuccess || hipDeviceGetAttribute(&cus, hipDeviceAttributeMultiprocessorCount, dev) != hipSuccess) { fprintf(stderr, "kernel_launch: device query failed\n"); grid = -1; return; }
        if (hipFuncSetAttribute((const void*)fwd, hipFuncAttributeMaxDynamicSharedMemorySize, LDS_BYTES) != hipSuccess) { fprintf(stderr, "kernel_launch: hipFuncSetAttribute failed\n"); grid = -1; return; }
        if (hipOccupancyMaxActiveBlocksPerMultiprocessor(&per_cu, (const void*)fwd, 512, LDS_BYTES) != hipSuccess || per_cu < 1) fprintf(stderr, "kernel_launch: occupancy query reports %d blocks per CU\n", per_cu);
        (void)hipGetLastError();
        grid = cus;
    }
    if (grid < 0) return;
    if (hipMemsetAsync((char*)d_ws + WS_CTL, 0, CTL_ZERO_BYTES, stream) != hipSuccess) { fprintf(stderr, "kernel_launch: memset failed\n"); return; }
    Args a{};
    for (int i = 0; i < 29; ++i) a.in[i] = (const float*)d_in[i];
    a.out = (float*)d_out; a.ws = (unsigned char*)d_ws;
#if MK_ONE_LAUNCH
    a.ph_lo = 0; a.ph_hi = N_PHASES;
    hipLaunchKernelGGL(fwd, dim3(grid), dim3(512), LDS_BYTES, stream, a);
#else
    for (int p = 0; p < N_PHASES; ++p) { a.ph_lo = p; a.ph_hi = p + 1; hipLaunchKernelGGL(fwd, dim3(grid), dim3(512), LDS_BYTES, stream, a); }
#endif
    const hipError_t le = hipPeekAtLastError();
    if (le != hipSuccess) fprintf(stderr, "kernel_launch: launch failed: %s\n", hipGetErrorName(le));
}
```

Measured before the change: 14.06 ms.

## Fold DeepNorm LayerNorms into GEMM epilogues via row statistics and weight-folded corrections

Removes the six standalone LayerNorm phases. Each residual epilogue now accumulates per-row sum and sum-of-squares with atomics and writes raw fp32 and bf16 pre-norm activations. The following GEMM applies the normalisation afterwards through rstd·acc + (c2 − c1·mu·rstd), using precomputed per-column weight sums (c1, c2). This saves a full read/write pass over the activations per sub-layer and cuts the phase and grid-barrier count. The costs are extra per-row stat loads and atomics in the epilogues, a larger zeroed control region, and bf16 GEMM inputs that are no longer normalised, which may change numerical accuracy.

Result: faster. 13.78 ms (-2.0%).

```diff
diff --git a/kernel.hip b/kernel.hip
--- a/kernel.hip
+++ b/kernel.hip
@@ -48,12 +48,16 @@
 constexpr float LAM_INIT = 0.2f;
 
 constexpr size_t MiB = 1u << 20;
-constexpr size_t WS_CTL = 0, CTL_ZERO_BYTES = 1 * MiB;
-constexpr size_t WS_TAB = 1 * MiB;
+constexpr size_t WS_CTL = 0, CTL_ZERO_BYTES = 4 * MiB;
+constexpr size_t WS_STATS = 1 * MiB;
+constexpr size_t WS_C12 = 3 * MiB;
+constexpr int C_INE = 0, C_INO = C_INE + 2 * 5120, C_UP0 = C_INO + 2 * 8192, C_UP1 = C_UP0 + 2 * 11264, C_PG0 = C_UP1 + 2 * 11264, C_PG1 = C_PG0 + 2 * 2048, C_END = C_PG1 + 2 * 2048;
+static_assert(WS_STATS + (size_t)6 * 34816 * 2 * 4 <= WS_C12 && WS_C12 + (size_t)C_END * 4 <= CTL_ZERO_BYTES, "CTL map");
+constexpr size_t WS_TAB = 4 * MiB;
 constexpr size_t TAB_BIAS = 0;
 constexpr size_t TAB_LB = 16384;
 constexpr size_t TAB_PWT = 65536;
-constexpr size_t WS_WGU = 2 * MiB;
+constexpr size_t WS_WGU = 5 * MiB;
 constexpr size_t WS_WD = WS_WGU + 176 * MiB;
 constexpr size_t WS_WINE = WS_WD + 88 * MiB;
 constexpr size_t WS_WOUTE = WS_WINE + 20 * MiB;
@@ -79,7 +83,7 @@
 constexpr size_t WS_KD = WS_GG + 136 * MiB;
 constexpr size_t WS_EB = WS_KD + 136 * MiB;
 static_assert(WS_EB + 17 * MiB <= WS_MIX && WS_VB + 96 * MiB <= WS_MIX && WS_H + 374 * MiB <= WS_MIX, "overlay map");
-constexpr size_t WS_Z = WS_R + 374 * MiB;
+constexpr size_t WS_XB2 = WS_R + 374 * MiB;
 constexpr size_t WS_END = WS_MIX + 136 * MiB;
 
 constexpr int CW_BAR = 4096;
@@ -251,64 +255,76 @@
     for (int i = 0; i < 4; ++i) r[i] = g[i] * fast_rcp(1.f + fast_exp2(-g[i] * LOG2E));
     return r; }
 
+__device__ __forceinline__ void ln_row(const float* st, int row, float& rstd, float& t  , float& mu) {
+    const f32x2 sv = *(const f32x2*)(st + 2 * (size_t)row); mu = sv.x * (1.f / D); const float var = sv.y * (1.f / D) - mu * mu; rstd = __builtin_amdgcn_rsqf(var + LN_EPS); t = mu * rstd; }
+__device__ __forceinline__ f32x4 fold4(f32x4 acc, float rstd, float t, f32x4 c1, f32x4 c2) { return acc * rstd + (c2 - c1 * t); }
+
 struct EpiFfnUp { static constexpr bool PERM = true;
-    bf16_t* H;
+    bf16_t* H; const float* st; const float* cv;
     __device__ __forceinline__ void operator()(AccRef acc, const Unit& u, int wr, int wc, int fr, int fq) const {
-        const int row0 = u.pm * BM + wr * 64 + fr, col0 = u.pn * HALF + wc * 32 + 8 * fq;
+        const int row0 = u.pm * BM + wr * 64 + fr, col0 = u.pn * HALF + wc * 32 + 8 * fq, ct = u.pn * BM + wc * 32 + 8 * fq;
+        f32x4 c1g[2], c1u[2], c2g[2], c2u[2];
+        if (st) {
+#pragma unroll
+            for (int n = 0; n < 2; ++n) { c1g[n] = *(const f32x4*)(cv + ct + 4 * n); c1u[n] = *(const f32x4*)(cv + ct + HALF + 4 * n); c2g[n] = *(const f32x4*)(cv + 2 * FF + ct + 4 * n); c2u[n] = *(const f32x4*)(cv + 2 * FF + ct + HALF + 4 * n); } }
 #pragma unroll
         for (int ai = 0; ai < 2; ++ai)
 #pragma unroll
-            for (int m = 0; m < 4; ++m) { bf16_t* p = H + (size_t)(row0 + ai * HALF + m * 16) * FF + col0;
-                const f32x4 h0 = silu4(acc[ai][0][m][0]) * acc[ai][1][m][0], h1 = silu4(acc[ai][0][m][1]) * acc[ai][1][m][1];
-                *(u32x4*)p = pack8(h0, h1); }
+            for (int m = 0; m < 4; ++m) { const int row = row0 + ai * HALF + m * 16; bf16_t* p = H + (size_t)row * FF + col0;
+                f32x4 g0 = acc[ai][0][m][0], g1 = acc[ai][0][m][1], u0 = acc[ai][1][m][0], u1 = acc[ai][1][m][1];
+                if (st) { float rstd, t, mu; ln_row(st, row, rstd, t, mu); g0 = fold4(g0, rstd, t, c1g[0], c2g[0]); g1 = fold4(g1, rstd, t, c1g[1], c2g[1]); u0 = fold4(u0, rstd, t, c1u[0], c2u[0]); u1 = fold4(u1, rstd, t, c1u[1], c2u[1]); }
+                *(u32x4*)p = pack8(silu4(g0) * u0, silu4(g1) * u1); }
     }
 };
 struct EpiResid { static constexpr bool PERM = true;
-    const float* xs0; const float* xs1; float* Z; float alpha, beta;
+    const float* xs0; const float* xs1; float* Z; bf16_t* ZB; const float* si; const float* gi; const float* bi; float* so; float alpha, beta;
     __device__ __forceinline__ void operator()(AccRef acc, const Unit& u, int wr, int wc, int fr, int fq) const {
         const int row0 = u.pm * BM + wr * 64 + fr, col0 = u.pn * BM + wc * 32 + 8 * fq;
         const float* xs = (u.pm < MP / BM) ? xs0 : xs1 - (size_t)MP * D;
+        f32x4 gv[2][2], bv[2][2];
+#pragma unroll
+        for (int bj = 0; bj < 2; ++bj)
+#pragma unroll
+            for (int n = 0; n < 2; ++n) { gv[bj][n] = (f32x4){1.f, 1.f, 1.f, 1.f}; bv[bj][n] = (f32x4){0.f, 0.f, 0.f, 0.f};
+                if (si) { gv[bj][n] = *(const f32x4*)(gi + col0 + bj * HALF + 4 * n); bv[bj][n] = *(const f32x4*)(bi + col0 + bj * HALF + 4 * n); } }
 #pragma unroll
         for (int ai = 0; ai < 2; ++ai)
 #pragma unroll
-            for (int m = 0; m < 4; ++m) { const size_t off = (size_t)(row0 + ai * HALF + m * 16) * D + col0;
-#pragma unroll
-                for (int bj = 0; bj < 2; ++bj) { const f32x4 x0 = *(const f32x4*)(xs + off + bj * HALF), x1 = *(const f32x4*)(xs + off + bj * HALF + 4);
-                    *(f32x4*)(Z + off + bj * HALF) = x0 * alpha + acc[ai][bj][m][0] * beta; *(f32x4*)(Z + off + bj * HALF + 4) = x1 * alpha + acc[ai][bj][m][1] * beta; } }
+            for (int m = 0; m < 4; ++m) { const int row = row0 + ai * HALF + m * 16; const size_t off = (size_t)row * D + col0;
+                float rstd = 1.f, t = 0.f, mu = 0.f; if (si) ln_row(si, row, rstd, t, mu);
+                float s1 = 0.f, s2 = 0.f;
+#pragma unroll
+                for (int bj = 0; bj < 2; ++bj) { f32x4 x0 = *(const f32x4*)(xs + off + bj * HALF), x1 = *(const f32x4*)(xs + off + bj * HALF + 4);
+                    if (si) { x0 = (x0 * rstd - t) * gv[bj][0] + bv[bj][0]; x1 = (x1 * rstd - t) * gv[bj][1] + bv[bj][1]; }
+                    const f32x4 z0 = x0 * alpha + acc[ai][bj][m][0] * beta, z1 = x1 * alpha + acc[ai][bj][m][1] * beta;
+                    *(f32x4*)(Z + off + bj * HALF) = z0; *(f32x4*)(Z + off + bj * HALF + 4) = z1; *(u32x4*)(ZB + off + bj * HALF) = pack8(z0, z1);
+                    s1 += (z0[0] + z0[1]) + (z0[2] + z0[3]) + (z1[0] + z1[1]) + (z1[2] + z1[3]);
+                    s2 += (z0[0] * z0[0] + z0[1] * z0[1]) + (z0[2] * z0[2] + z0[3] * z0[3]) + (z1[0] * z1[0] + z1[1] * z1[1]) + (z1[2] * z1[2] + z1[3] * z1[3]); }
+                s1 += __shfl_xor(s1, 16); s2 += __shfl_xor(s2, 16); s1 += __shfl_xor(s1, 32); s2 += __shfl_xor(s2, 32);
+                if (fq == 0) { unsafeAtomicAdd(so + 2 * (size_t)row, s1); unsafeAtomicAdd(so + 2 * (size_t)row + 1, s2); }
+                if (m & 1) __builtin_amdgcn_sched_barrier(0); }
     }
 };
 struct EpiInEven { static constexpr bool PERM = true;
-    float* U; bf16_t* QB; bf16_t* KB; bf16_t* VB; float* nk0; float* nk1; float* nv0; float* nv1;
+    float* U; bf16_t* QB; bf16_t* KB; bf16_t* VB; float* nk0; float* nk1; float* nv0; float* nv1; const float* st; const float* cv;
     __device__ __forceinline__ void operator()(AccRef acc, const Unit& u, int wr, int wc, int fr, int fq) const {
-        const int row0 = u.pm * BM + wr * 64 + fr, cin = wc * 32 + 8 * fq; const bool prompt = u.pm < MP / BM;
-        if (u.pn < 2) {
-            const int col0 = u.pn * BM + cin;
-#pragma unroll
-            for (int ai = 0; ai < 2; ++ai)
-#pragma unroll
-                for (int m = 0; m < 4; ++m) { float* p = U + (size_t)(row0 + ai * HALF + m * 16) * POOLW + col0;
-#pragma unroll
-                    for (int bj = 0; bj < 2; ++bj) { *(f32x4*)(p + bj * HALF) = acc[ai][bj][m][0]; *(f32x4*)(p + bj * HALF + 4) = acc[ai][bj][m][1]; } }
-        } else if (u.pn < 8) {
-            const int col0 = (u.pn - 2) * BM + cin;
-#pragma unroll
-            for (int ai = 0; ai < 2; ++ai)
-#pragma unroll
-                for (int m = 0; m < 4; ++m) { bf16_t* p = QB + (size_t)(row0 + ai * HALF + m * 16) * DAW + col0;
-#pragma unroll
-                    for (int bj = 0; bj < 2; ++bj) *(u32x4*)(p + bj * HALF) = pack8(acc[ai][bj][m][0] * QSCALE, acc[ai][bj][m][1] * QSCALE); }
-        } else {
-            const bool isk = u.pn < 14; const int col0 = (u.pn - (isk ? 8 : 14)) * BM + cin;
-            float* o32 = isk ? (prompt ? nk0 : nk1 - (size_t)MP * DAW) : (prompt ? nv0 : nv1 - (size_t)MP * DAW);
-            bf16_t* o16 = isk ? KB : VB;
-#pragma unroll
-            for (int ai = 0; ai < 2; ++ai)
-#pragma unroll
-                for (int m = 0; m < 4; ++m) { const size_t off = (size_t)(row0 + ai * HALF + m * 16) * DAW + col0;
-#pragma unroll
-                    for (int bj = 0; bj < 2; ++bj) { *(f32x4*)(o32 + off + bj * HALF) = acc[ai][bj][m][0]; *(f32x4*)(o32 + off + bj * HALF + 4) = acc[ai][bj][m][1];
-                        if (prompt) *(u32x4*)(o16 + off + bj * HALF) = pack8(acc[ai][bj][m][0], acc[ai][bj][m][1]); } }
-        }
+        const int row0 = u.pm * BM + wr * 64 + fr, cin = wc * 32 + 8 * fq, ct = u.pn * BM + cin; const bool prompt = u.pm < MP / BM;
+        f32x4 c1[2][2], c2[2][2];
+#pragma unroll
+        for (int bj = 0; bj < 2; ++bj)
+#pragma unroll
+            for (int n = 0; n < 2; ++n) { c1[bj][n] = *(const f32x4*)(cv + ct + bj * HALF + 4 * n); c2[bj][n] = *(const f32x4*)(cv + IN_EVEN + ct + bj * HALF + 4 * n); }
+        const int kind = u.pn < 2 ? 0 : u.pn < 8 ? 1 : u.pn < 14 ? 2 : 3; const int col0 = (u.pn - (kind == 0 ? 0 : kind == 1 ? 2 : kind == 2 ? 8 : 14)) * BM + cin;
+        float* o32 = kind == 2 ? (prompt ? nk0 : nk1 - (size_t)MP * DAW) : (prompt ? nv0 : nv1 - (size_t)MP * DAW); bf16_t* o16 = kind == 2 ? KB : VB;
+#pragma unroll
+        for (int ai = 0; ai < 2; ++ai)
+#pragma unroll
+            for (int m = 0; m < 4; ++m) { const int row = row0 + ai * HALF + m * 16; float rstd, t, mu; ln_row(st, row, rstd, t, mu);
+#pragma unroll
+                for (int bj = 0; bj < 2; ++bj) { const f32x4 v0 = fold4(acc[ai][bj][m][0], rstd, t, c1[bj][0], c2[bj][0]), v1 = fold4(acc[ai][bj][m][1], rstd, t, c1[bj][1], c2[bj][1]);
+                    if (kind == 0) { float* p = U + (size_t)row * POOLW + col0 + bj * HALF; *(f32x4*)p = v0; *(f32x4*)(p + 4) = v1; }
+                    else if (kind == 1) { *(u32x4*)(QB + (size_t)row * DAW + col0 + bj * HALF) = pack8(v0 * QSCALE, v1 * QSCALE); }
+                    else { const size_t off = (size_t)row * DAW + col0 + bj * HALF; *(f32x4*)(o32 + off) = v0; *(f32x4*)(o32 + off + 4) = v1; if (prompt) *(u32x4*)(o16 + off) = pack8(v0, v1); } } }
     }
 };
 __device__ __forceinline__ float scan16(float x) {
@@ -317,10 +333,15 @@
 #undef DPP_SHR
     return x; }
 struct EpiInOdd { static constexpr bool PERM = true;
-    unsigned char* wsb; const float* lbv;
+    unsigned char* wsb; const float* lbv; const float* st; const float* cv;
     __device__ __forceinline__ void operator()(AccRef acc, const Unit& u, int wr, int wc, int fr, int fq) const {
-        const int row0 = u.pm * BM + wr * 64 + fr, cb = (u.pn >> 1) * HALF + wc * 32 + 8 * fq;
+        const int row0 = u.pm * BM + wr * 64 + fr, cb = (u.pn >> 1) * HALF + wc * 32 + 8 * fq, ct = u.pn * BM + wc * 32 + 8 * fq;
 #define AT(T, base, boff) ((T*)(wsb + (size_t)(unsigned)((base) + (boff))))
+        f32x4 c1[2][2], c2[2][2];
+#pragma unroll
+        for (int bj = 0; bj < 2; ++bj)
+#pragma unroll
+            for (int n = 0; n < 2; ++n) { c1[bj][n] = *(const f32x4*)(cv + ct + bj * HALF + 4 * n); c2[bj][n] = *(const f32x4*)(cv + IN_ODD + ct + bj * HALF + 4 * n); }
         if ((u.pn & 1) == 0) {
             const f32x4 lb0 = *(const f32x4*)(lbv + cb), lb1 = *(const f32x4*)(lbv + cb + 4);
             const int l15 = (int)((threadIdx.x & 48u) | 15u);
@@ -328,23 +349,25 @@
             for (int ai = 0; ai < 2; ++ai)
 #pragma unroll
                 for (int m = 0; m < 4; ++m) { const int row = row0 + ai * HALF + m * 16; const unsigned off = ((unsigned)row * D + cb) * 2u;
+                    float rstd, t, mu; ln_row(st, row, rstd, t, mu);
                     f32x4 qe[2], ki[2], kd[2]; float* e = AT(float, (unsigned)WS_EB, ((unsigned)(row >> 4) * D + cb) * 4u);
 #pragma unroll
-                    for (int n = 0; n < 2; ++n)
-#pragma unroll
-                        for (int i = 0; i < 4; ++i) { const float q = acc[ai][0][m][n][i], z = acc[ai][1][m][n][i], lb = n ? lb1[i] : lb0[i];
+                    for (int n = 0; n < 2; ++n) { const f32x4 qv = fold4(acc[ai][0][m][n], rstd, t, c1[0][n], c2[0][n]), zv = fold4(acc[ai][1][m][n], rstd, t, c1[1][n], c2[1][n]);
+#pragma unroll
+                        for (int i = 0; i < 4; ++i) { const float q = qv[i], z = zv[i], lb = n ? lb1[i] : lb0[i];
                             const float sg = fast_rcp(1.f + fast_exp2(-z * LOG2E)); const float f = lb + (1.f - lb) * sg, kk = (1.f - lb) * (1.f - sg);
                             const float b = scan16(__builtin_amdgcn_logf(f)); const float bl = __shfl(b, l15, 64);
                             qe[n][i] = q * fast_rcp(1.f + fast_exp2(-q * LOG2E)) * fast_exp2(b); ki[n][i] = kk * fast_exp2(-b); kd[n][i] = kk * fast_exp2(bl - b);
-                            if (fr == 15) e[4 * n + i] = fast_exp2(b); }
+                            if (fr == 15) e[4 * n + i] = fast_exp2(b); } }
                     *AT(u32x4, (unsigned)WS_QE, off) = pack8(qe[0], qe[1]); *AT(u32x4, (unsigned)WS_KI, off) = pack8(ki[0], ki[1]); *AT(u32x4, (unsigned)WS_KD, off) = pack8(kd[0], kd[1]);
                     __builtin_amdgcn_sched_barrier(0); }
         } else {
 #pragma unroll
             for (int ai = 0; ai < 2; ++ai)
 #pragma unroll
-                for (int m = 0; m < 4; ++m) { const unsigned off = ((unsigned)(row0 + ai * HALF + m * 16) * D + cb) * 2u;
-                    *AT(u32x4, (unsigned)WS_VV, off) = pack8(acc[ai][0][m][0], acc[ai][0][m][1]); *AT(u32x4, (unsigned)WS_GG, off) = pack8(silu4(acc[ai][1][m][0]), silu4(acc[ai][1][m][1])); }
+                for (int m = 0; m < 4; ++m) { const int row = row0 + ai * HALF + m * 16; const unsigned off = ((unsigned)row * D + cb) * 2u; float rstd, t, mu; ln_row(st, row, rstd, t, mu);
+                    *AT(u32x4, (unsigned)WS_VV, off) = pack8(fold4(acc[ai][0][m][0], rstd, t, c1[0][0], c2[0][0]), fold4(acc[ai][0][m][1], rstd, t, c1[0][1], c2[0][1]));
+                    *AT(u32x4, (unsigned)WS_GG, off) = pack8(silu4(fold4(acc[ai][1][m][0], rstd, t, c1[1][0], c2[1][0])), silu4(fold4(acc[ai][1][m][1], rstd, t, c1[1][1], c2[1][1]))); }
         }
 #undef AT
     }
@@ -362,23 +385,30 @@
     }
 };
 struct EpiPle { static constexpr bool PERM = true;
-    float* X; bf16_t* XB; const bf16_t* PU; float* y0; float* y1; int last;
+    float* X; bf16_t* XBo; const bf16_t* PU; float* y0; float* y1; const float* st; const float* cv; const float* gi; const float* bi; int last;
     __device__ __forceinline__ void operator()(AccRef acc, const Unit& u, int wr, int wc, int fr, int fq) const {
         const int row0 = u.pm * BM + wr * 64 + fr, col0 = u.pn * BM + wc * 32 + 8 * fq;
         float* yo = (u.pm < MP / BM) ? y0 : y1 - (size_t)MP * D;
-#pragma unroll
-        for (int ai = 0; ai < 2; ++ai)
-#pragma unroll
-            for (int m = 0; m < 4; ++m) { const size_t off = (size_t)(row0 + ai * HALF + m * 16) * D + col0;
-#pragma unroll
-                for (int bj = 0; bj < 2; ++bj) { const size_t o = off + bj * HALF;
-                    const f32x4 x0 = *(const f32x4*)(X + o), x1 = *(const f32x4*)(X + o + 4); const u32x4 pw = *(const u32x4*)(PU + o);
+        float rs[8], ts[8];
+#pragma unroll
+        for (int r = 0; r < 8; ++r) { float mu; ln_row(st, row0 + (r >> 2) * HALF + (r & 3) * 16, rs[r], ts[r], mu); }
+#pragma unroll
+        for (int bj = 0; bj < 2; ++bj) { const int c = col0 + bj * HALF;
+            const f32x4 g0 = *(const f32x4*)(gi + c), g1 = *(const f32x4*)(gi + c + 4), b0 = *(const f32x4*)(bi + c), b1 = *(const f32x4*)(bi + c + 4);
+            const f32x4 ca0 = *(const f32x4*)(cv + c), ca1 = *(const f32x4*)(cv + c + 4), cb0 = *(const f32x4*)(cv + D + c), cb1 = *(const f32x4*)(cv + D + c + 4);
+#pragma unroll
+            for (int ai = 0; ai < 2; ++ai)
+#pragma unroll
+                for (int m = 0; m < 4; ++m) { const int r = ai * 4 + m; const size_t o = (size_t)(row0 + ai * HALF + m * 16) * D + c; const float rstd = rs[r], t = ts[r];
+                    const f32x4 x0 = (*(const f32x4*)(X + o) * rstd - t) * g0 + b0, x1 = (*(const f32x4*)(X + o + 4) * rstd - t) * g1 + b1;
+                    const f32x4 a0 = fold4(acc[ai][bj][m][0], rstd, t, ca0, cb0), a1 = fold4(acc[ai][bj][m][1], rstd, t, ca1, cb1);
+                    const u32x4 pw = *(const u32x4*)(PU + o);
                     const f32x4 p0 = {bflo(pw.x), bfhi(pw.x), bflo(pw.y), bfhi(pw.y)}, p1 = {bflo(pw.z), bfhi(pw.z), bflo(pw.w), bfhi(pw.w)};
                     f32x4 r0, r1;
 #pragma unroll
-                    for (int i = 0; i < 4; ++i) { r0[i] = x0[i] + sigmoidf_(acc[ai][bj][m][0][i]) * p0[i]; r1[i] = x1[i] + sigmoidf_(acc[ai][bj][m][1][i]) * p1[i]; }
+                    for (int i = 0; i < 4; ++i) { r0[i] = x0[i] + sigmoidf_(a0[i]) * p0[i]; r1[i] = x1[i] + sigmoidf_(a1[i]) * p1[i]; }
                     if (last) { *(f32x4*)(yo + o) = r0; *(f32x4*)(yo + o + 4) = r1; }
-                    else { *(f32x4*)(X + o) = r0; *(f32x4*)(X + o + 4) = r1; *(u32x4*)(XB + o) = pack8(r0, r1); } } }
+                    else { *(f32x4*)(X + o) = r0; *(f32x4*)(X + o + 4) = r1; *(u32x4*)(XBo + o) = pack8(r0, r1); } } }
     }
 };
 }
@@ -451,22 +481,31 @@
                  O_PLP = O_VS + (size_t)MS * DAW, O_PLS = O_PLP + (size_t)NB_P * 15 * POOLW, O_HGP = O_PLS + (size_t)NB_S * 15 * POOLW, O_HGS = O_HGP + (size_t)NB_P * HGH * 128 * 128,
                  O_END = O_HGS + (size_t)NB_S * HGH * 128 * 128;
 
-__device__ __forceinline__ void tr_item(const float* W, int K, int N, bf16_t* WT, int k0, int n0, int drow0, LAS float* scr, int lane) {
+__device__ __forceinline__ void tr_item(const float* W, int K, int N, bf16_t* WT, int k0, int n0, int drow0, LAS float* scr, int lane, const float* g, const float* b, float* cv, int ncv) {
 #pragma unroll 8
     for (int i = 0; i < 32; ++i) { const int kk = 2 * i + (lane >> 5); scr[kk * 33 + (lane & 31)] = W[(size_t)(k0 + kk) * N + n0 + (lane & 31)]; }
     LDS_WAIT(); asm volatile("" ::: "memory");
+    if (g) {
+        const int n = lane & 31, kh = (lane >> 5) * 32; float s1 = 0.f, s2 = 0.f;
+#pragma unroll 8
+        for (int kk = 0; kk < 32; ++kk) { const float w = scr[(kh + kk) * 33 + n]; const float ws_ = w * g[k0 + kh + kk]; const float wr = bflo(cvt_pk_bf16(ws_, 0.f));
+            scr[(kh + kk) * 33 + n] = wr; s1 += wr; s2 += w * b[k0 + kh + kk]; }
+        s1 += __shfl_xor(s1, 32); s2 += __shfl_xor(s2, 32);
+        if (lane < 32) { unsafeAtomicAdd(cv + drow0 + n, s1); unsafeAtomicAdd(cv + ncv + drow0 + n, s2); }
+        LDS_WAIT(); asm volatile("" ::: "memory");
+    }
     const int c = lane & 7;
 #pragma unroll
-    for (int j = 0; j < 4; ++j) { const int n = (lane >> 3) + 8 * j; const LAS float* s = scr + (8 * c) * 33 + n;
-        u32x4 o; o.x = cvt_pk_bf16(s[0 * 33], s[1 * 33]); o.y = cvt_pk_bf16(s[2 * 33], s[3 * 33]); o.z = cvt_pk_bf16(s[4 * 33], s[5 * 33]); o.w = cvt_pk_bf16(s[6 * 33], s[7 * 33]);
+    for (int j = 0; j < 4; ++j) { const int n = (lane >> 3) + 8 * j; const LAS float* sp = scr + (8 * c) * 33 + n;
+        u32x4 o; o.x = cvt_pk_bf16(sp[0 * 33], sp[1 * 33]); o.y = cvt_pk_bf16(sp[2 * 33], sp[3 * 33]); o.z = cvt_pk_bf16(sp[4 * 33], sp[5 * 33]); o.w = cvt_pk_bf16(sp[6 * 33], sp[7 * 33]);
         *(u32x4*)(WT + (size_t)(drow0 + n) * K + k0 + 8 * c) = o; }
     LDS_WAIT(); asm volatile("" ::: "memory");
 }
-__device__ __forceinline__ void tr_matrix_item(const float* W, int K, int N, bf16_t* WT, int kind, int item, LAS float* scr, int lane) {
+__device__ __forceinline__ void tr_matrix_item(const float* W, int K, int N, bf16_t* WT, int kind, int item, LAS float* scr, int lane, const float* g = nullptr, const float* b = nullptr, float* cv = nullptr, int ncv = 0) {
     const int nblk = N / 32, kb = item / nblk, nb = item % nblk, n0 = 32 * nb;
     const int drow0 = kind == 0 ? n0 : kind == 3 ? (512 * ((n0 & 2047) >> 7) + ((n0 >> 11) >> 1) * 256 + ((n0 >> 11) & 1) * 128 + (n0 & 127))
                                    : (256 * (n0 >> 7) + (n0 & 127) + (kind == 2 ? 128 : 0));
-    tr_item(W, K, N, WT, 64 * kb, n0, drow0, scr, lane);
+    tr_item(W, K, N, WT, 64 * kb, n0, drow0, scr, lane, g, b, cv, ncv);
 }
 __device__ __forceinline__ int t5_bucket(int rel) {
     const int n = rel < 0 ? -rel : rel; int b;
@@ -485,21 +524,23 @@
         int r = it;
         if (r < 4 * I_FFN) { const int s = r / I_FFN; r -= s * I_FFN;
             bf16_t* wgu = (bf16_t*)(ws + WS_WGU) + (size_t)s * 2 * FF * D; bf16_t* wd = (bf16_t*)(ws + WS_WD) + (size_t)s * D * FF;
-            if (r < I_GU) tr_matrix_item(a.in[I_WG] + (size_t)s * D * FF, D, FF, wgu, 1, r, scr, lane);
-            else if (r < 2 * I_GU) tr_matrix_item(a.in[I_WU] + (size_t)s * D * FF, D, FF, wgu, 2, r - I_GU, scr, lane);
+            const bool fold = (s & 1) != 0; const float* lg = fold ? a.in[I_LNG] + (size_t)((s >> 1) * 3 + 1) * D : nullptr; const float* lb_ = fold ? a.in[I_LNB] + (size_t)((s >> 1) * 3 + 1) * D : nullptr;
+            float* cv = (float*)(ws + WS_C12) + ((s >> 1) ? C_UP1 : C_UP0);
+            if (r < I_GU) tr_matrix_item(a.in[I_WG] + (size_t)s * D * FF, D, FF, wgu, 1, r, scr, lane, lg, lb_, cv, 2 * FF);
+            else if (r < 2 * I_GU) tr_matrix_item(a.in[I_WU] + (size_t)s * D * FF, D, FF, wgu, 2, r - I_GU, scr, lane, lg, lb_, cv, 2 * FF);
             else tr_matrix_item(a.in[I_WD] + (size_t)s * FF * D, FF, D, wd, 0, r - 2 * I_GU, scr, lane);
             continue; }
         r -= 4 * I_FFN;
-        if (r < I_INE) { tr_matrix_item(a.in[I_WINE], D, IN_EVEN, (bf16_t*)(ws + WS_WINE), 0, r, scr, lane); continue; } r -= I_INE;
+        if (r < I_INE) { tr_matrix_item(a.in[I_WINE], D, IN_EVEN, (bf16_t*)(ws + WS_WINE), 0, r, scr, lane, a.in[I_LNG], a.in[I_LNB], (float*)(ws + WS_C12) + C_INE, IN_EVEN); continue; } r -= I_INE;
         if (r < I_SQ) { tr_matrix_item(a.in[I_WOUTE], D, D, (bf16_t*)(ws + WS_WOUTE), 0, r, scr, lane); continue; } r -= I_SQ;
-        if (r < I_INO) { tr_matrix_item(a.in[I_WINO], D, IN_ODD, (bf16_t*)(ws + WS_WINO), 3, r, scr, lane); continue; } r -= I_INO;
+        if (r < I_INO) { tr_matrix_item(a.in[I_WINO], D, IN_ODD, (bf16_t*)(ws + WS_WINO), 3, r, scr, lane, a.in[I_LNG] + (size_t)3 * D, a.in[I_LNB] + (size_t)3 * D, (float*)(ws + WS_C12) + C_INO, IN_ODD); continue; } r -= I_INO;
         if (r < I_SQ) { tr_matrix_item(a.in[I_WOUTO], D, D, (bf16_t*)(ws + WS_WOUTO), 0, r, scr, lane); continue; } r -= I_SQ;
-        if (r < I_SQ) { tr_matrix_item(a.in[I_WPG], D, D, (bf16_t*)(ws + WS_WPG), 0, r, scr, lane); continue; } r -= I_SQ;
-        if (r < I_SQ) { tr_matrix_item(a.in[I_WPG] + (size_t)D * D, D, D, (bf16_t*)(ws + WS_WPG) + (size_t)D * D, 0, r, scr, lane); continue; } r -= I_SQ;
+        if (r < I_SQ) { tr_matrix_item(a.in[I_WPG], D, D, (bf16_t*)(ws + WS_WPG), 0, r, scr, lane, a.in[I_LNG] + (size_t)2 * D, a.in[I_LNB] + (size_t)2 * D, (float*)(ws + WS_C12) + C_PG0, D); continue; } r -= I_SQ;
+        if (r < I_SQ) { tr_matrix_item(a.in[I_WPG] + (size_t)D * D, D, D, (bf16_t*)(ws + WS_WPG) + (size_t)D * D, 0, r, scr, lane, a.in[I_LNG] + (size_t)5 * D, a.in[I_LNB] + (size_t)5 * D, (float*)(ws + WS_C12) + C_PG1, D); continue; } r -= I_SQ;
         if (r < I_PU) { tr_matrix_item(a.in[I_WPU], PLE, D, (bf16_t*)(ws + WS_WPU), 0, r, scr, lane); continue; } r -= I_PU;
         tr_matrix_item(a.in[I_WPU] + (size_t)PLE * D, PLE, D, (bf16_t*)(ws + WS_WPU) + (size_t)D * PLE, 0, r, scr, lane);
     }
-    { const size_t gt = (size_t)gw * 64 + lane, GT = (size_t)NGW * 64; bf16_t* XB = (bf16_t*)(ws + WS_XB);
+    { const size_t gt = (size_t)gw * 64 + lane, GT = (size_t)NGW * 64; bf16_t* XB = (bf16_t*)(ws + WS_XB2);
       for (size_t i = gt; i < (size_t)M * D / 8; i += GT) { const size_t e = i * 8; const float* src = e < (size_t)MP * D ? a.in[I_XP] + e : a.in[I_XS] + (e - (size_t)MP * D);
           const f32x4 v0 = *(const f32x4*)src, v1 = *(const f32x4*)(src + 4); *(u32x4*)(XB + e) = pg8::pack8(v0, v1); }
       bf16_t* PB = (bf16_t*)(ws + WS_PB);
@@ -827,7 +868,7 @@
     }
 }
 
-constexpr int N_PHASES = 25;
+constexpr int N_PHASES = 19;
 __global__ void __launch_bounds__(512, 2) fwd(Args a) {
     extern __shared__ __attribute__((aligned(16))) unsigned char lds_raw[];
     LAS unsigned char* lds = (LAS unsigned char*)lds_raw;
@@ -853,70 +894,71 @@
     auto wsp_ = [&]() -> unsigned char* { unsigned char* p_ = a.ws; asm volatile("" : "+s"(p_)); return p_; };
 #define X WSP(float, WS_X)
 #define XB WSP(bf16_t, WS_XB)
+#define XB2 WSP(bf16_t, WS_XB2)
 #define H WSP(bf16_t, WS_H)
 #define MIX WSP(bf16_t, WS_MIX)
 #define PU WSP(bf16_t, WS_PU)
-#define Zb WSP(float, WS_Z)
+#define STAT(i) (WSP(float, WS_STATS) + (size_t)(i) * M * 2)
+#define CV(off) (WSP(float, WS_C12) + (off))
 
     if (KIND(0) && IN(0)) { for (int rep = 0; rep < REP_P0; ++rep) p0_prologue(a, lds, vcu, NGW); } SEAM(0);
 
-#pragma unroll
+#pragma unroll 1
     for (int l = 0; l < 2; ++l) {
-        const int pb = 1 + 12 * l;
+        const int pb = 1 + 9 * l;
         const float* lng = a.in[I_LNG] + (size_t)l * 3 * D; const float* lnb = a.in[I_LNB] + (size_t)l * 3 * D;
-#pragma unroll
+#pragma unroll 1
         for (int j = 0; j < 2; ++j) {
-            const int p = pb + 7 * j; const int s = 2 * l + j;
-            if (KIND(1) && IN(p)) { pg8::Gemm g{(l == 1 && j == 0) ? MIX : XB  , (const bf16_t*)(wsp_() + WS_WGU) + (size_t)s * 2 * FF * D, M, 2 * FF, D}; pg8::StaticOrder S; S.init(M, 2 * FF, G, (int)blockIdx.x);
-                pg8::EpiFfnUp E{H}; for (int rep = 0; rep < REP_UP; ++rep) pg8::gemm_phase<pg8::EpiFfnUp, pg8::StaticOrder, true, true>(lds, g, S, E); }
+            const int p = pb + 5 * j; const int s = 2 * l + j;
+            if (KIND(1) && IN(p)) { pg8::Gemm g{j == 0 ? XB2 : XB, (const bf16_t*)(wsp_() + WS_WGU) + (size_t)s * 2 * FF * D, M, 2 * FF, D}; pg8::StaticOrder S; S.init(M, 2 * FF, G, (int)blockIdx.x);
+                pg8::EpiFfnUp E{H, j == 0 ? nullptr : STAT(3 * l + 1), CV(l == 0 ? C_UP0 : C_UP1)};
+                for (int rep = 0; rep < REP_UP; ++rep) pg8::gemm_phase<pg8::EpiFfnUp, pg8::StaticOrder, true, true>(lds, g, S, E); }
             SEAM(p);
             if (KIND(2) && IN(p + 1)) { pg8::Gemm g{H, (const bf16_t*)(wsp_() + WS_WD) + (size_t)s * D * FF, M, D, FF}; pg8::StaticOrder S; S.init(M, D, G, (int)blockIdx.x);
                 const bool first = (l == 0 && j == 0);
-                pg8::EpiResid E{first ? a.in[I_XP] : X, first ? a.in[I_XS] : X + (size_t)MP * D, Zb, ALPHA, 0.5f};
-                for (int rep = 0; rep < REP_DN; ++rep) pg8::gemm_phase<pg8::EpiResid, pg8::StaticOrder, true, true>(lds, g, S, E); }
+                pg8::EpiResid E{first ? a.in[I_XP] : X, first ? a.in[I_XS] : X + (size_t)MP * D, X, XB, j == 0 ? nullptr : STAT(3 * l + 1), lng + D, lnb + D, STAT(3 * l + 2 * j), ALPHA, 0.5f};
+                pg8::gemm_phase<pg8::EpiResid, pg8::StaticOrder, true, true>(lds, g, S, E); }
             SEAM(p + 1);
-            if (KIND(3) && IN(p + 2)) for (int rep = 0; rep < REP_LN; ++rep) ln_phase(Zb, X, XB, lng + (size_t)(2 * j) * D, lnb + (size_t)(2 * j) * D, vcu, NGW);
-            SEAM(p + 2);
             if (j == 0) {
                 if (l == 0) {
-                    if (KIND(4) && IN(pb + 3)) { pg8::Gemm g{XB, (const bf16_t*)(wsp_() + WS_WINE), M, IN_EVEN, D}; pg8::StaticOrder S; S.init(M, IN_EVEN, G, (int)blockIdx.x);
-                        pg8::EpiInEven E{(float*)(wsp_() + WS_U), (bf16_t*)(wsp_() + WS_QB), (bf16_t*)(wsp_() + WS_KB), (bf16_t*)(wsp_() + WS_VB), a.out + O_KP, a.out + O_KS, a.out + O_VP, a.out + O_VS};
+                    if (KIND(4) && IN(pb + 2)) { pg8::Gemm g{XB, (const bf16_t*)(wsp_() + WS_WINE), M, IN_EVEN, D}; pg8::StaticOrder S; S.init(M, IN_EVEN, G, (int)blockIdx.x);
+                        pg8::EpiInEven E{(float*)(wsp_() + WS_U), (bf16_t*)(wsp_() + WS_QB), (bf16_t*)(wsp_() + WS_KB), (bf16_t*)(wsp_() + WS_VB), a.out + O_KP, a.out + O_KS, a.out + O_VP, a.out + O_VS, STAT(0), CV(C_INE)};
                         for (int rep = 0; rep < REP_INE; ++rep) pg8::gemm_phase<pg8::EpiInEven, pg8::StaticOrder, true, true>(lds, g, S, E); }
+                    SEAM(pb + 2);
+                    if (IN(pb + 3)) { if (KIND(5)) for (int rep = 0; rep < REP_ATT; ++rep) attn_phase(a, lds, rep); if (KIND(6)) for (int rep = 0; rep < REP_POOL; ++rep) pool_phase(a, lds); }
                     SEAM(pb + 3);
-                    if (IN(pb + 4)) { if (KIND(5)) for (int rep = 0; rep < REP_ATT; ++rep) attn_phase(a, lds, rep); if (KIND(6)) for (int rep = 0; rep < REP_POOL; ++rep) pool_phase(a, lds); }
-                    SEAM(pb + 4);
                 } else {
-                    if (KIND(7) && IN(pb + 3)) { pg8::Gemm g{XB, (const bf16_t*)(wsp_() + WS_WINO), M, IN_ODD, D}; pg8::StaticOrder S; S.init(M, IN_ODD, G, (int)blockIdx.x);
-                        pg8::EpiInOdd E{wsp_(), (const float*)(wsp_() + WS_TAB + TAB_LB)};
+                    if (KIND(7) && IN(pb + 2)) { pg8::Gemm g{XB, (const bf16_t*)(wsp_() + WS_WINO), M, IN_ODD, D}; pg8::StaticOrder S; S.init(M, IN_ODD, G, (int)blockIdx.x);
+                        pg8::EpiInOdd E{wsp_(), (const float*)(wsp_() + WS_TAB + TAB_LB), STAT(3), CV(C_INO)};
                         pg8::gemm_phase<pg8::EpiInOdd, pg8::StaticOrder, true, true>(lds, g, S, E); }
+                    SEAM(pb + 2);
+                    if (KIND(8) && IN(pb + 3)) for (int rep = 0; rep < REP_HG; ++rep) hgrn_phase(a, lds);
                     SEAM(pb + 3);
-                    if (KIND(8) && IN(pb + 4)) for (int rep = 0; rep < REP_HG; ++rep) hgrn_phase(a, lds);
-                    SEAM(pb + 4);
                 }
-                if (KIND(9) && IN(pb + 5)) { pg8::Gemm g{MIX, (const bf16_t*)(wsp_() + (l == 0 ? WS_WOUTE : WS_WOUTO)), M, D, D}; pg8::StaticOrder S; S.init(M, D, G, (int)blockIdx.x);
-                    pg8::EpiResid E{X, X + (size_t)MP * D, Zb, ALPHA, 1.0f};
+                if (KIND(9) && IN(pb + 4)) { pg8::Gemm g{MIX, (const bf16_t*)(wsp_() + (l == 0 ? WS_WOUTE : WS_WOUTO)), M, D, D}; pg8::StaticOrder S; S.init(M, D, G, (int)blockIdx.x);
+                    pg8::EpiResid E{X, X + (size_t)MP * D, X, XB, STAT(3 * l), lng, lnb, STAT(3 * l + 1), ALPHA, 1.0f};
                     pg8::gemm_phase<pg8::EpiResid, pg8::StaticOrder, true, true>(lds, g, S, E); }
-                SEAM(pb + 5);
-                if (KIND(3) && IN(pb + 6)) for (int rep = 0; rep < REP_LN; ++rep) ln_phase(Zb, X, XB, lng + (size_t)1 * D, lnb + (size_t)1 * D, vcu, NGW);
-                SEAM(pb + 6);
+                SEAM(pb + 4);
             }
         }
-        if (KIND(10) && IN(pb + 10)) { pg8::Gemm g{(const bf16_t*)(wsp_() + WS_PB) + (size_t)l * M * PLE, (const bf16_t*)(wsp_() + WS_WPU) + (size_t)l * D * PLE, M, D, PLE}; pg8::StaticOrder S; S.init(M, D, G, (int)blockIdx.x);
+        if (KIND(10) && IN(pb + 7)) { pg8::Gemm g{(const bf16_t*)(wsp_() + WS_PB) + (size_t)l * M * PLE, (const bf16_t*)(wsp_() + WS_WPU) + (size_t)l * D * PLE, M, D, PLE}; pg8::StaticOrder S; S.init(M, D, G, (int)blockIdx.x);
             pg8::EpiBf16 E{PU, D}; pg8::gemm_phase<pg8::EpiBf16, pg8::StaticOrder, true, true>(lds, g, S, E); }
-        SEAM(pb + 10);
-        if (KIND(11) && IN(pb + 11)) { pg8::Gemm g{XB, (const bf16_t*)(wsp_() + WS_WPG) + (size_t)l * D * D, M, D, D}; pg8::StaticOrder S; S.init(M, D, G, (int)blockIdx.x);
-            pg8::EpiPle E{X, MIX, PU, a.out + O_YP, a.out + O_YS, l == 1 ? 1 : 0};
+        SEAM(pb + 7);
+        if (KIND(11) && IN(pb + 8)) { pg8::Gemm g{XB, (const bf16_t*)(wsp_() + WS_WPG) + (size_t)l * D * D, M, D, D}; pg8::StaticOrder S; S.init(M, D, G, (int)blockIdx.x);
+            pg8::EpiPle E{X, XB2, PU, a.out + O_YP, a.out + O_YS, STAT(3 * l + 2), CV(l == 0 ? C_PG0 : C_PG1), lng + 2 * D, lnb + 2 * D, l == 1 ? 1 : 0};
             pg8::gemm_phase<pg8::EpiPle, pg8::StaticOrder, true, true>(lds, g, S, E); }
-        SEAM(pb + 11);
+        SEAM(pb + 8);
     }
 #undef IN
 #undef SEAM
 #undef X
 #undef XB
+#undef XB2
 #undef H
 #undef MIX
 #undef PU
-#undef Zb
+#undef STAT
+#undef CV
 #undef WSP
 }
 
```
